# Kernel optimization log

Hardware: AMD Instinct MI355X
Metric: run time of the kernel (lower is better)

The kernel has to match this reference:

```python
"""Hybrid streaming-encoder trunk: 4 interleaved layers alternating between a
multi-scale causal pooling mixer (PoolFormer style, layers 0 and 2) and a chunked
spatial-gating MLP mixer (gMLP style, layers 1 and 3). Every layer is followed by
a 4-head cross-attention into 256 memory tokens and a squared-ReLU channel MLP.
Pre-RMSNorm before every sub-layer, plain residual adds, one final RMSNorm.

Inputs:  x   (BATCH, SEQ, D_MODEL) float32
         mem (BATCH, N_MEM, D_MODEL) float32
         plus per-layer parameters (see setup_inputs)
Output:  (BATCH, SEQ, D_MODEL)
"""
import jax, jax.numpy as jnp
from jax import lax

D_MODEL = 1024
BATCH = 16
SEQ = 4096
DEPTH = 4

CHUNK = 64
N_MIXERS = 2
POOL_WINDOWS = (2, 4, 8, 16)
N_POOL_GROUPS = len(POOL_WINDOWS)
POOL_GROUP_DIM = D_MODEL // N_POOL_GROUPS
SGU_BLOCK = 128
SGU_GROUPS = 4
SGU_DIM = D_MODEL
SGU_GROUP_DIM = SGU_DIM // SGU_GROUPS
N_MEM = 256
MEM_HEADS = 4
MEM_HEAD_DIM = D_MODEL // MEM_HEADS
D_FF = 4 * D_MODEL
EPS = 1e-6
N_A_LAYERS = (DEPTH + 1) // 2
N_B_LAYERS = DEPTH // 2


def rmsnorm(x, g):
    xf = x.astype(jnp.float32)
    y = xf * lax.rsqrt(jnp.mean(xf * xf, axis=-1, keepdims=True) + EPS)
    return (y * g.astype(jnp.float32)).astype(x.dtype)


def layernorm(x, g, b):
    xf = x.astype(jnp.float32)
    mu = jnp.mean(xf, axis=-1, keepdims=True)
    var = jnp.mean(jnp.square(xf - mu), axis=-1, keepdims=True)
    y = (xf - mu) * lax.rsqrt(var + EPS)
    return (y * g.astype(jnp.float32) + b.astype(jnp.float32)).astype(x.dtype)


def pool_mixer(h, w_grp, scale):
    """Multi-scale trailing-mean pooling minus identity, per-group linear map,
    per-channel scale. h: (B,S,D); w_grp: (G,Dg,Dg); scale: (D,)."""
    B, S, D = h.shape
    hf = h.astype(jnp.float32)
    cs = jnp.pad(jnp.cumsum(hf, axis=1), ((0, 0), (1, 0), (0, 0)))
    csg = cs.reshape(B, S + 1, N_POOL_GROUPS, POOL_GROUP_DIM)
    hg = hf.reshape(B, S, N_POOL_GROUPS, POOL_GROUP_DIM)
    t = jnp.arange(S)
    outs = []
    for g, w in enumerate(POOL_WINDOWS):
        c = csg[:, :, g]
        lo = jnp.maximum(t + 1 - w, 0)
        count = jnp.minimum(t + 1, w).astype(jnp.float32)
        mean = (c[:, t + 1] - c[:, lo]) / count[None, :, None]
        outs.append(mean - hg[:, :, g])
    pooled = jnp.stack(outs, axis=2)
    mixed = jnp.einsum('bsgc,gcd->bsgd', pooled, w_grp.astype(jnp.float32)).reshape(B, S, D)
    return (mixed * scale.astype(jnp.float32)).astype(h.dtype)


def sgu_mask():
    """Chunk-causal mask inside a 128-position block: p may read q iff
    chunk(q) <= chunk(p) (diagonal included)."""
    p = jnp.arange(SGU_BLOCK)
    return (p[:, None] // CHUNK) >= (p[None, :] // CHUNK)


def sgu_mixer(h, w_in, ln_g, ln_b, w_s, b_s, w_out):
    """gMLP spatial gating: z = gelu(h W_in) = [u, v]; v = LN(v);
    s = W_s v + b (per head group, within 128-position blocks); out = (u*s) W_out.
    w_in: (D,2*SGU_DIM); w_s: (G,128,128); b_s: (G,128); w_out: (SGU_DIM,D)."""
    B, S, D = h.shape
    z = jax.nn.gelu(h @ w_in)
    u, v = jnp.split(z, 2, axis=-1)
    v = layernorm(v, ln_g, ln_b)
    nblk = S // SGU_BLOCK
    v = v.reshape(B, nblk, SGU_BLOCK, SGU_GROUPS, SGU_GROUP_DIM)
    ws = jnp.where(sgu_mask()[None], w_s, jnp.zeros_like(w_s))
    s = jnp.einsum('gpq,bnqgc->bnpgc', ws, v) + b_s.T[None, None, :, :, None]
    s = s.reshape(B, S, SGU_DIM)
    return (u * s) @ w_out


def mem_attention(h, m, w_q, w_kv, w_o):
    """4-head cross-attention from frames into memory tokens.
    h: (B,S,D); m: (B,N_MEM,D)."""
    B, S, D = h.shape
    q = (h @ w_q).reshape(B, S, MEM_HEADS, MEM_HEAD_DIM)
    k, v = jnp.split(m @ w_kv, 2, axis=-1)
    k = k.reshape(B, N_MEM, MEM_HEADS, MEM_HEAD_DIM)
    v = v.reshape(B, N_MEM, MEM_HEADS, MEM_HEAD_DIM)
    scores = jnp.einsum('bshd,bnhd->bhsn', q, k).astype(jnp.float32) * (MEM_HEAD_DIM ** -0.5)
    p = jax.nn.softmax(scores, axis=-1).astype(v.dtype)
    o = jnp.einsum('bhsn,bnhd->bshd', p, v).reshape(B, S, D)
    return o @ w_o


def squared_relu_mlp(h, w1, w2):
    return jnp.square(jax.nn.relu(h @ w1)) @ w2


def setup_inputs(seed: int = 0) -> dict:
    key = jax.random.key(seed)
    ks = jax.random.split(key, 24)
    f32 = jnp.float32

    def nrm(k, shape, scale):
        return jax.random.normal(k, shape, f32) * scale

    def gain(k, shape):
        return 1.0 + 0.05 * jax.random.normal(k, shape, f32)

    out_scale = 0.5
    return {
        "x": jax.random.normal(ks[0], (BATCH, SEQ, D_MODEL), f32),
        "mem": jax.random.normal(ks[1], (BATCH, N_MEM, D_MODEL), f32),
        "norm_mix_g": gain(ks[2], (DEPTH, D_MODEL)),
        "norm_mem_g": gain(ks[3], (DEPTH, D_MODEL)),
        "norm_memkv_g": gain(ks[4], (DEPTH, D_MODEL)),
        "norm_ffn_g": gain(ks[5], (DEPTH, D_MODEL)),
        "final_norm_g": gain(ks[6], (D_MODEL,)),
        "pool_w": nrm(ks[7], (N_A_LAYERS, N_POOL_GROUPS, POOL_GROUP_DIM, POOL_GROUP_DIM), POOL_GROUP_DIM ** -0.5),
        "pool_scale": 0.5 + 0.05 * jax.random.normal(ks[8], (N_A_LAYERS, D_MODEL), f32),
        "sgu_w_in": nrm(ks[9], (N_B_LAYERS, D_MODEL, 2 * SGU_DIM), D_MODEL ** -0.5),
        "sgu_ln_g": gain(ks[10], (N_B_LAYERS, SGU_DIM)),
        "sgu_ln_b": nrm(ks[11], (N_B_LAYERS, SGU_DIM), 0.02),
        "sgu_w_s": nrm(ks[12], (N_B_LAYERS, SGU_GROUPS, SGU_BLOCK, SGU_BLOCK), 0.5 * SGU_BLOCK ** -0.5),
        "sgu_b_s": gain(ks[13], (N_B_LAYERS, SGU_GROUPS, SGU_BLOCK)),
        "sgu_w_out": nrm(ks[14], (N_B_LAYERS, SGU_DIM, D_MODEL), out_scale * SGU_DIM ** -0.5),
        "mem_w_q": nrm(ks[15], (DEPTH, D_MODEL, D_MODEL), D_MODEL ** -0.5),
        "mem_w_kv": nrm(ks[16], (DEPTH, D_MODEL, 2 * D_MODEL), D_MODEL ** -0.5),
        "mem_w_o": nrm(ks[17], (DEPTH, D_MODEL, D_MODEL), out_scale * D_MODEL ** -0.5),
        "ffn_w1": nrm(ks[18], (DEPTH, D_MODEL, D_FF), D_MODEL ** -0.5),
        "ffn_w2": nrm(ks[19], (DEPTH, D_FF, D_MODEL), out_scale * D_FF ** -0.5),
    }


def reference(x, mem, norm_mix_g, norm_mem_g, norm_memkv_g, norm_ffn_g, final_norm_g,
              pool_w, pool_scale, sgu_w_in, sgu_ln_g, sgu_ln_b, sgu_w_s, sgu_b_s, sgu_w_out,
              mem_w_q, mem_w_kv, mem_w_o, ffn_w1, ffn_w2):
    for i in range(DEPTH):
        h = rmsnorm(x, norm_mix_g[i])
        j = i // N_MIXERS
        if i % N_MIXERS == 0:
            x = x + pool_mixer(h, pool_w[j], pool_scale[j])
        else:
            x = x + sgu_mixer(h, sgu_w_in[j], sgu_ln_g[j], sgu_ln_b[j],
                              sgu_w_s[j], sgu_b_s[j], sgu_w_out[j])
        h = rmsnorm(x, norm_mem_g[i])
        m = rmsnorm(mem, norm_memkv_g[i])
        x = x + mem_attention(h, m, mem_w_q[i], mem_w_kv[i], mem_w_o[i])
        h = rmsnorm(x, norm_ffn_g[i])
        x = x + squared_relu_mlp(h, ffn_w1[i], ffn_w2[i])
    return rmsnorm(x, final_norm_g)
```

## Files before the change

### kernel.hip

```cpp
#include <hip/hip_runtime.h>
#include <hip/hip_cooperative_groups.h>
#include <cstdio>
#include <cstdint>
namespace cg = cooperative_groups;

#ifndef MK_SINGLE
#define MK_SINGLE 1
#endif

#define LAS __attribute__((address_space(3)))
typedef unsigned short bf16_t;
typedef short bf16x8 __attribute__((ext_vector_type(8)));
typedef float f32x4 __attribute__((ext_vector_type(4)));
typedef float f32x2 __attribute__((ext_vector_type(2)));
typedef float f32x16 __attribute__((ext_vector_type(16)));
typedef unsigned u32x4 __attribute__((ext_vector_type(4)));
typedef unsigned u32x2 __attribute__((ext_vector_type(2)));

constexpr int D = 1024, BATCH = 16, SEQ = 4096, DEPTH = 4, FF = 4096, NMEM = 256;
constexpr int M = BATCH * SEQ;
constexpr int MR = BATCH * NMEM;
constexpr float EPS = 1e-6f;
constexpr float QSCALE = 0.0625f * 1.4426950408889634f;

constexpr size_t MiB = 1u << 20;
constexpr size_t WS_H = 0, WS_T1 = 0, WS_O = 128 * MiB, WS_Z = 256 * MiB;
constexpr size_t WS_XB = 512 * MiB;
constexpr size_t WS_KALL = 640 * MiB, WS_VTALL = 672 * MiB, WS_MEMB = 704 * MiB;
constexpr size_t WS_SSQ0 = 712 * MiB, WS_SSQ1 = 716 * MiB, WS_VSTAT = 720 * MiB, WS_RSTDMEM = 728 * MiB;
constexpr size_t WS_CTL = 730 * MiB, CTL_BYTES = 16384;
constexpr size_t WS_WQ = 736 * MiB, WS_WO = 744 * MiB, WS_W1 = 752 * MiB, WS_W2 = 784 * MiB, WS_WK = 816 * MiB, WS_WV = 824 * MiB;
constexpr size_t WS_WIN = 832 * MiB, WS_WOUT = 840 * MiB, WS_PW = 844 * MiB, WS_END = 845 * MiB;

constexpr int LDS_BYTES = 147456;

struct Params {
    const float* in[20];
    float* out;
    unsigned char* ws;
    int ph_lo, ph_hi;
};

__device__ __forceinline__ unsigned cvt_pk_bf16(float lo, float hi) { unsigned r; asm volatile("v_cvt_pk_bf16_f32 %0, %1, %2" : "=v"(r) : "v"(lo), "v"(hi)); return r; }
__device__ __forceinline__ float wave_sum(float v) {
#pragma unroll
    for (int o = 1; o < 64; o <<= 1) v += __shfl_xor(v, o);
    return v;
}
__device__ __forceinline__ float gelu_tanh(float x) {
    const float y = 0.7978845608028654f * (x + 0.044715f * x * x * x);
    const float e = __builtin_amdgcn_exp2f(-2.0f * 1.4426950408889634f * y);
    return x * __builtin_amdgcn_rcpf(1.0f + e);
}

__device__ __forceinline__ int sig23(int r) { return (r & ~12) | ((r & 4) << 1) | ((r & 8) >> 1); }
namespace pg8 {
constexpr int BM = 256, BK = 64, HALF = 128, HTB = HALF * BK * 2, STAGE_BYTES = 8 * HTB, NXCD = 8, WGM = 8;
__host__ __device__ __forceinline__ int lds_byte(int r, int c) { const int st = (r >> 4) * 2 + (c >> 5), rr = r & 15, cc = c & 31, ob = rr * 64 + cc * 2; return st * 1024 + (ob ^ (((ob >> 9) & 1) << 5)); }
__host__ __device__ __forceinline__ void stage_rc(int b, int& R, int& C) { const int st = b / 1024, sb = b % 1024, swz = sb ^ (((sb >> 9) & 1) << 5); R = (st >> 1) * 16 + swz / 64; C = (st & 1) * 32 + (swz % 64) / 2; }
__host__ __device__ __forceinline__ int perm32(int rho) { const int n = rho >> 4, i = rho & 15; return 8 * (i >> 2) + 4 * n + (i & 3); }

struct Unit { int pm, pn; };
struct Gemm { const bf16_t* A; const bf16_t* Bt; int M, N, K, lda, ldb, acol; };

struct StaticOrder {
    int nM, nN, nwg, G, c;
    __device__ void init(int M_, int N_, int G_, int c_) { nM = M_ / BM; nN = N_ / BM; nwg = nM * nN; G = G_; c = c_; }
    __device__ bool next(int i, Unit& u) const {
        const long L = (long)i * G + c; if (L >= nwg) return false;
        int wgid = (int)L; { const int q = nwg / NXCD, r = nwg % NXCD, xcd = wgid % NXCD, off = wgid / NXCD; wgid = (xcd < r ? xcd * (q + 1) : r * (q + 1) + (xcd - r) * q) + off; }
        const int nig = WGM * nN, gid = wgid / nig, fm = gid * WGM, gsz = (nM - fm) < WGM ? (nM - fm) : WGM;
        u.pm = fm + ((wgid % nig) % gsz); u.pn = (wgid % nig) / gsz; return true;
    }
};

__device__ __forceinline__ float rstd_from_slots(const float* ssq, int row, int fq) {
    const f32x4 v = *(const f32x4*)(ssq + (size_t)row * 16 + fq * 4);
    float s = (v[0] + v[1]) + (v[2] + v[3]);
    s += __shfl_xor(s, 16); s += __shfl_xor(s, 32);
    return __builtin_amdgcn_rsqf(s * (1.0f / 1024.0f) + EPS);
}

template <int MODE> struct EpiAct {
    bf16_t* O; int ldc; const float* ssq; float scale; const float* rvec; float* vstat;
    __device__ __forceinline__ void operator()(const f32x4 (&acc)[2][2][4][2], const Unit& u, int wr, int wc, int fr, int fq) const {
        const int row0 = u.pm * BM + wr * 64 + fr, col0 = u.pn * BM + wc * 32 + 8 * fq;
        f32x4 cs[2][2];
        if (MODE == 3) {
#pragma unroll
            for (int bj = 0; bj < 2; ++bj) { cs[bj][0] = *(const f32x4*)(rvec + col0 + bj * HALF); cs[bj][1] = *(const f32x4*)(rvec + col0 + bj * HALF + 4); }
        }
#pragma unroll
        for (int ai = 0; ai < 2; ++ai)
#pragma unroll
            for (int m = 0; m < 4; ++m) {
                const int row = row0 + ai * HALF + m * 16;
                float rs = 1.f;
                if (MODE == 0 || MODE == 1 || MODE == 2) rs = rstd_from_slots(ssq, row, fq);
                if (MODE == 0) rs *= scale;
                if (MODE == 4) rs = rvec[row];
                bf16_t* rowp = O + (size_t)row * ldc + col0;
                if (MODE == 4) { const int b = row >> 8, n = row & 255; rowp = O + ((size_t)(b * 4) << 16) + (sig23(n) << 6); }
                if (MODE == 3) { const int Lh = row >> 8, d = row & 255; rowp = O + ((size_t)((Lh >> 2) * 64 + (Lh & 3)) << 16) + ((d >> 6) << 14) + ((d & 63) << 8); }
                float s1 = 0.f, s2 = 0.f;
#pragma unroll
                for (int bj = 0; bj < 2; ++bj) {
                    f32x4 v0 = acc[ai][bj][m][0] * rs, v1 = acc[ai][bj][m][1] * rs;
                    if (MODE == 3) { v0 = acc[ai][bj][m][0] * cs[bj][0]; v1 = acc[ai][bj][m][1] * cs[bj][1]; }
                    if (MODE == 1) {
#pragma unroll
                        for (int j = 0; j < 4; ++j) { const float a = v0[j] > 0.f ? v0[j] : 0.f, b = v1[j] > 0.f ? v1[j] : 0.f; v0[j] = a * a; v1[j] = b * b; }
                    }
                    if (MODE == 2) {
#pragma unroll
                        for (int j = 0; j < 4; ++j) { v0[j] = gelu_tanh(v0[j]); v1[j] = gelu_tanh(v1[j]); }
#pragma unroll
                        for (int j = 0; j < 4; ++j) { s1 += v0[j] + v1[j]; s2 += v0[j] * v0[j] + v1[j] * v1[j]; }
                    }
                    u32x4 w; w.x = cvt_pk_bf16(v0[0], v0[1]); w.y = cvt_pk_bf16(v0[2], v0[3]); w.z = cvt_pk_bf16(v1[0], v1[1]); w.w = cvt_pk_bf16(v1[2], v1[3]);
                    bf16_t* sp = rowp + bj * HALF;
                    if (MODE == 4) { const int col = col0 + bj * HALF, L = col >> 10, h = (col >> 8) & 3, d = col & 255; sp = rowp + ((size_t)(L * 64 + h) << 16) + ((d >> 6) << 14) + (d & 63); }
                    if (MODE == 3) { const int col = col0 + bj * HALF, b = col >> 8, n = col & 255; sp = rowp + ((size_t)(b * 4) << 16) + n; }
                    __builtin_nontemporal_store(w, (u32x4*)sp);
                }
                if (MODE == 2) {
                    s1 += __shfl_xor(s1, 16); s1 += __shfl_xor(s1, 32); s2 += __shfl_xor(s2, 16); s2 += __shfl_xor(s2, 32);
                    if (u.pn >= 4 && fq == 0) { vstat[(size_t)row * 32 + (u.pn - 4) * 4 + wc] = s1; vstat[(size_t)row * 32 + 16 + (u.pn - 4) * 4 + wc] = s2; }
                }
            }
    }
};
template <bool F32IN> struct EpiResid {
    const float* xin; bf16_t* xb; float* ssq;
    __device__ __forceinline__ void operator()(const f32x4 (&acc)[2][2][4][2], const Unit& u, int wr, int wc, int fr, int fq) const {
        const int row0 = u.pm * BM + wr * 64 + fr, col0 = u.pn * BM + wc * 32 + 8 * fq;
#pragma unroll
        for (int ai = 0; ai < 2; ++ai)
#pragma unroll
            for (int m = 0; m < 4; ++m) {
                const int row = row0 + ai * HALF + m * 16; const size_t off = (size_t)row * D + col0;
                float ss = 0.f;
#pragma unroll
                for (int bj = 0; bj < 2; ++bj) {
                    f32x4 a0, a1;
                    if (F32IN) { a0 = *(const f32x4*)(xin + off + bj * HALF); a1 = *(const f32x4*)(xin + off + bj * HALF + 4); }
                    else { const u32x4 r = *(const u32x4*)(xb + off + bj * HALF);
                        a0 = (f32x4){__uint_as_float(r.x << 16), __uint_as_float(r.x & 0xffff0000u), __uint_as_float(r.y << 16), __uint_as_float(r.y & 0xffff0000u)};
                        a1 = (f32x4){__uint_as_float(r.z << 16), __uint_as_float(r.z & 0xffff0000u), __uint_as_float(r.w << 16), __uint_as_float(r.w & 0xffff0000u)}; }
                    const f32x4 v0 = a0 + acc[ai][bj][m][0], v1 = a1 + acc[ai][bj][m][1];
                    u32x4 w; w.x = cvt_pk_bf16(v0[0], v0[1]); w.y = cvt_pk_bf16(v0[2], v0[3]); w.z = cvt_pk_bf16(v1[0], v1[1]); w.w = cvt_pk_bf16(v1[2], v1[3]);
                    __builtin_nontemporal_store(w, (u32x4*)(xb + off + bj * HALF));
                    const unsigned ww[4] = {w.x, w.y, w.z, w.w};
#pragma unroll
                    for (int j = 0; j < 4; ++j) { const float lo = __uint_as_float(ww[j] << 16), hi = __uint_as_float(ww[j] & 0xffff0000u); ss += lo * lo + hi * hi; }
                }
                ss += __shfl_xor(ss, 16); ss += __shfl_xor(ss, 32);
                if (fq == 0) ssq[(size_t)row * 16 + u.pn * 4 + wc] = ss;
                asm volatile("" ::: "memory");
            }
    }
};

template <class Epi>
__device__ __forceinline__ void gemm_phase(LAS unsigned char* lds, const Gemm g, const StaticOrder& S, const Epi& E) {
    int tid_ = threadIdx.x; asm volatile("" : "+v"(tid_));
    const int tid = tid_, wid = __builtin_amdgcn_readfirstlane(tid >> 6), lane = tid & 63, wr = wid >> 2, wc = wid & 3, fr = lane & 15, fq = lane >> 4;
    const int nt = g.K / BK;
    unsigned voffA[2], voffB[2];
#pragma unroll
    for (int i = 0; i < 2; ++i) { int R, C; stage_rc(tid * 16 + i * 8192, R, C); const int Rb = (R & ~31) + perm32(R & 31);
        voffA[i] = (unsigned)(R * g.lda + C) * 2u; voffB[i] = (unsigned)(Rb * g.ldb + C) * 2u; }
    const size_t kstep = (size_t)(BK * 2);
    const size_t hstepA = (size_t)HALF * g.lda * 2, hstepB = (size_t)HALF * g.ldb * 2;
    const size_t tstepA = 2 * hstepA, tstepB = 2 * hstepB, cstepA = (size_t)g.acol * 2;
    const unsigned ldsw = (unsigned)wid * 1024u;
    const int aoff = lds_byte(wr * 64 + fr, fq * 8), boff = lds_byte(wc * 32 + fr, fq * 8);
#define PG8_SA(b, h) (((b) * 2 + (h)) * HTB)
#define PG8_SB(b, h) ((4 + (b) * 2 + (h)) * HTB)
#define PG8_STAGE(bufoff, gbase, voff) do { _Pragma("unroll") for (int _i = 0; _i < 2; ++_i) \
        __builtin_amdgcn_global_load_lds((const unsigned*)((const char*)(gbase) + (voff)[_i]), (LAS unsigned*)(lds + (bufoff) + ldsw + _i * 8192), 16, 0, 0); } while (0)
#define PG8_LDA(dst, b, h) do { _Pragma("unroll") for (int m = 0; m < 4; ++m) _Pragma("unroll") for (int k = 0; k < 2; ++k) dst[m][k] = *(const LAS bf16x8*)(lds + PG8_SA(b, h) + aoff + m * 2048 + k * 1024); } while (0)
#define PG8_LDB(dst, b, h) do { _Pragma("unroll") for (int n = 0; n < 2; ++n) _Pragma("unroll") for (int k = 0; k < 2; ++k) dst[n][k] = *(const LAS bf16x8*)(lds + PG8_SB(b, h) + boff + n * 2048 + k * 1024); } while (0)
#define PG8_MMA(ai, bj, At, Bt) do { __builtin_amdgcn_s_setprio(1); _Pragma("unroll") for (int m = 0; m < 4; ++m) _Pragma("unroll") for (int n = 0; n < 2; ++n) _Pragma("unroll") for (int k = 0; k < 2; ++k) \
        acc[ai][bj][m][n] = __builtin_amdgcn_mfma_f32_16x16x32_bf16(Bt[n][k], At[m][k], acc[ai][bj][m][n], 0, 0, 0); __builtin_amdgcn_s_setprio(0); } while (0)
#define PG8_WAIT_V(n) asm volatile("s_waitcnt vmcnt(" #n ")" ::: "memory")
#define PG8_WAIT_L(n) asm volatile("s_waitcnt lgkmcnt(" #n ")" ::: "memory")
#define PG8_BAR __builtin_amdgcn_s_barrier()
#define PG8_SCHED __builtin_amdgcn_sched_barrier(0)
    Unit cur, nxt; int ui = 0;
    if (!S.next(0, cur)) return;
    f32x4 acc[2][2][4][2];
#pragma unroll
    for (int a = 0; a < 2; ++a)
#pragma unroll
        for (int b = 0; b < 2; ++b)
#pragma unroll
            for (int m = 0; m < 4; ++m)
#pragma unroll
                for (int n = 0; n < 2; ++n) acc[a][b][m][n] = (f32x4){0.f, 0.f, 0.f, 0.f};
    bf16x8 At[4][2], B0[2][2], B1[2][2];
    const char* cA = (const char*)g.A + (size_t)cur.pm * tstepA + (size_t)cur.pn * cstepA; const char* cB = (const char*)g.Bt + (size_t)cur.pn * tstepB;
    PG8_STAGE(PG8_SB(0, 0), cB, voffB); PG8_STAGE(PG8_SB(0, 1), cB + hstepB, voffB); PG8_STAGE(PG8_SA(0, 0), cA, voffA); PG8_STAGE(PG8_SA(0, 1), cA + hstepA, voffA);
    if (wr == 1) PG8_BAR;
    PG8_WAIT_V(2); PG8_BAR;
    PG8_STAGE(PG8_SB(1, 0), cB + kstep, voffB); PG8_STAGE(PG8_SA(1, 0), cA + kstep, voffA); PG8_STAGE(PG8_SB(1, 1), cB + hstepB + kstep, voffB);
    PG8_WAIT_V(6); PG8_BAR;
    for (;;) {
        const bool has_next = S.next(ui + 1, nxt);
        const char* nA = has_next ? (const char*)g.A + (size_t)nxt.pm * tstepA + (size_t)nxt.pn * cstepA : cA; const char* nB = has_next ? (const char*)g.Bt + (size_t)nxt.pn * tstepB : cB;
        for (int t = 0; t < nt; t += 2) {
            const bool last = (t == nt - 2);
            const char* a1 = cA + (size_t)(t + 1) * kstep;
            const char* a2 = last ? nA : cA + (size_t)(t + 2) * kstep; const char* b2 = last ? nB : cB + (size_t)(t + 2) * kstep;
            const char* a3 = a2 + kstep; const char* b3 = b2 + kstep;
            PG8_LDB(B0, 0, 0); PG8_LDB(B1, 0, 1); PG8_SCHED; PG8_LDA(At, 0, 0); PG8_STAGE(PG8_SA(1, 1), a1 + hstepA, voffA);
            PG8_WAIT_V(8); PG8_WAIT_L(0); PG8_BAR; PG8_MMA(0, 0, At, B0); PG8_MMA(0, 1, At, B1); PG8_BAR; PG8_SCHED;
            PG8_LDA(At, 0, 1); PG8_STAGE(PG8_SB(0, 0), b2, voffB); PG8_STAGE(PG8_SB(0, 1), b2 + hstepB, voffB); PG8_STAGE(PG8_SA(0, 0), a2, voffA);
            PG8_WAIT_V(8); PG8_WAIT_L(0); PG8_BAR; PG8_MMA(1, 0, At, B0); PG8_MMA(1, 1, At, B1); PG8_BAR; PG8_SCHED;
            PG8_LDB(B0, 1, 0); PG8_LDB(B1, 1, 1); PG8_SCHED; PG8_LDA(At, 1, 0); PG8_STAGE(PG8_SA(0, 1), a2 + hstepA, voffA);
            PG8_WAIT_V(8); PG8_WAIT_L(0); PG8_BAR; PG8_MMA(0, 0, At, B0); PG8_MMA(0, 1, At, B1); PG8_BAR; PG8_SCHED;
            PG8_LDA(At, 1, 1); PG8_STAGE(PG8_SB(1, 0), b3, voffB); PG8_STAGE(PG8_SB(1, 1), b3 + hstepB, voffB); PG8_STAGE(PG8_SA(1, 0), a3, voffA);
            PG8_WAIT_V(8); PG8_WAIT_L(0); PG8_BAR; PG8_MMA(1, 0, At, B0); PG8_MMA(1, 1, At, B1); PG8_BAR; PG8_SCHED;
        }
        if (wr == 0) PG8_BAR;
        E(acc, cur, wr, wc, fr, fq);
        if (!has_next) break;
#pragma unroll
        for (int a = 0; a < 2; ++a)
#pragma unroll
            for (int b = 0; b < 2; ++b)
#pragma unroll
                for (int m = 0; m < 4; ++m)
#pragma unroll
                    for (int n = 0; n < 2; ++n) acc[a][b][m][n] = (f32x4){0.f, 0.f, 0.f, 0.f};
        cur = nxt; cA = nA; cB = nB; ++ui;
        if (wr == 1) PG8_BAR;
    }
    PG8_WAIT_V(0);
    PG8_BAR;
#undef PG8_SA
#undef PG8_SB
#undef PG8_STAGE
#undef PG8_LDA
#undef PG8_LDB
#undef PG8_MMA
#undef PG8_WAIT_V
#undef PG8_WAIT_L
#undef PG8_BAR
#undef PG8_SCHED
}
}

struct MatDesc { const float* src; int ldw, K, N; bf16_t* dst; int ldt; const float* ks; const float* ns; };

__device__ __forceinline__ void transpose_item(const MatDesc& d, LAS float* scr, int item, int lane) {
    const int nblk = d.N / 32, kb = item / nblk, nb = item % nblk, k0 = 64 * kb, n0 = 32 * nb;
    const int n4 = lane & 7, rr = lane >> 3;
    f32x4 nsv = (f32x4){1.f, 1.f, 1.f, 1.f};
    if (d.ns) nsv = *(const f32x4*)(d.ns + n0 + 4 * n4);
    f32x4 v[8];
#pragma unroll
    for (int j = 0; j < 8; ++j) v[j] = *(const f32x4*)(d.src + (size_t)(k0 + rr + 8 * j) * d.ldw + n0 + 4 * n4);
#pragma unroll
    for (int j = 0; j < 8; ++j) { const int kk = rr + 8 * j; f32x4 w = v[j] * nsv; if (d.ks) w = w * d.ks[k0 + kk];
        scr[kk * 33 + 4 * n4 + 0] = w[0]; scr[kk * 33 + 4 * n4 + 1] = w[1]; scr[kk * 33 + 4 * n4 + 2] = w[2]; scr[kk * 33 + 4 * n4 + 3] = w[3]; }
    asm volatile("s_waitcnt lgkmcnt(0)" ::: "memory");
    const int c = lane & 7;
#pragma unroll
    for (int j = 0; j < 4; ++j) { const int n = (lane >> 3) + 8 * j; const LAS float* s = scr + (8 * c) * 33 + n;
        u32x4 o; o.x = cvt_pk_bf16(s[0 * 33], s[1 * 33]); o.y = cvt_pk_bf16(s[2 * 33], s[3 * 33]); o.z = cvt_pk_bf16(s[4 * 33], s[5 * 33]); o.w = cvt_pk_bf16(s[6 * 33], s[7 * 33]);
        *(u32x4*)(d.dst + (size_t)(n0 + n) * d.ldt + k0 + 8 * c) = o; }
    asm volatile("s_waitcnt lgkmcnt(0)" ::: "memory");
}

enum { I_X = 0, I_MEM, I_G_MIX, I_G_MEM, I_G_MEMKV, I_G_FFN, I_G_FINAL, I_POOL_W, I_POOL_SCALE, I_SGU_WIN, I_SGU_LNG, I_SGU_LNB, I_SGU_WS, I_SGU_BS, I_SGU_WOUT, I_WQ, I_WKV, I_WO, I_W1, I_W2 };

__device__ __forceinline__ MatDesc get_mat(const Params& P, int id) {
    MatDesc d; d.ks = nullptr; d.ns = nullptr;
    unsigned char* ws = P.ws;
    if (id < 24) {
        const int L = id / 6, t = id % 6;
        if (t == 0)      { d.src = P.in[I_WQ] + (size_t)L * D * D; d.ldw = D; d.K = D; d.N = D; d.dst = (bf16_t*)(ws + WS_WQ) + (size_t)L * D * D; d.ldt = D; d.ks = P.in[I_G_MEM] + L * D; }
        else if (t == 1) { d.src = P.in[I_WKV] + (size_t)L * D * 2 * D; d.ldw = 2 * D; d.K = D; d.N = D; d.dst = (bf16_t*)(ws + WS_WK) + (size_t)L * D * D; d.ldt = D; d.ks = P.in[I_G_MEMKV] + L * D; }
        else if (t == 2) { d.src = P.in[I_WKV] + (size_t)L * D * 2 * D + D; d.ldw = 2 * D; d.K = D; d.N = D; d.dst = (bf16_t*)(ws + WS_WV) + (size_t)L * D * D; d.ldt = D; d.ks = P.in[I_G_MEMKV] + L * D; }
        else if (t == 3) { d.src = P.in[I_WO] + (size_t)L * D * D; d.ldw = D; d.K = D; d.N = D; d.dst = (bf16_t*)(ws + WS_WO) + (size_t)L * D * D; d.ldt = D; }
        else if (t == 4) { d.src = P.in[I_W1] + (size_t)L * D * FF; d.ldw = FF; d.K = D; d.N = FF; d.dst = (bf16_t*)(ws + WS_W1) + (size_t)L * D * FF; d.ldt = D; d.ks = P.in[I_G_FFN] + L * D; }
        else             { d.src = P.in[I_W2] + (size_t)L * D * FF; d.ldw = D; d.K = FF; d.N = D; d.dst = (bf16_t*)(ws + WS_W2) + (size_t)L * D * FF; d.ldt = FF; }
    } else if (id < 28) {
        const int j = (id - 24) >> 1, t = (id - 24) & 1;
        if (t == 0) { d.src = P.in[I_SGU_WIN] + (size_t)j * D * 2 * D; d.ldw = 2 * D; d.K = D; d.N = 2 * D; d.dst = (bf16_t*)(ws + WS_WIN) + (size_t)j * D * 2 * D; d.ldt = D; d.ks = P.in[I_G_MIX] + (2 * j + 1) * D; }
        else        { d.src = P.in[I_SGU_WOUT] + (size_t)j * D * D; d.ldw = D; d.K = D; d.N = D; d.dst = (bf16_t*)(ws + WS_WOUT) + (size_t)j * D * D; d.ldt = D; }
    } else {
        const int jg = id - 28, j = jg >> 2, g = jg & 3;
        d.src = P.in[I_POOL_W] + (size_t)jg * 256 * 256; d.ldw = 256; d.K = 256; d.N = 256; d.dst = (bf16_t*)(ws + WS_PW) + (size_t)jg * 256 * 256; d.ldt = 256;
        d.ks = P.in[I_G_MIX] + (2 * j) * D + g * 256; d.ns = P.in[I_POOL_SCALE] + j * D + g * 256;
    }
    return d;
}
__device__ __forceinline__ int mat_items(int id) {
    if (id < 24) { const int t = id % 6; return (t >= 4) ? 2048 : 512; }
    if (id < 28) return ((id - 24) & 1) ? 512 : 1024;
    return 32;
}

__device__ __forceinline__ void prologue_phase(const Params& P, LAS unsigned char* lds, int G) {
    int tid_ = threadIdx.x; asm volatile("" : "+v"(tid_));
    const int tid = tid_, lane = tid & 63, wave = __builtin_amdgcn_readfirstlane(tid >> 6);
    LAS float* scr = (LAS float*)(lds + wave * 16384);
    const int gw = blockIdx.x * 8 + wave, NGW = G * 8;
    constexpr int NITEMS = 4 * (4 * 512 + 2 * 2048) + 2 * (1024 + 512) + 8 * 32;
    for (int it = gw; it < NITEMS; it += NGW) {
        int r = it, id = 0;
        for (; id < 36; ++id) { const int n = mat_items(id); if (r < n) break; r -= n; }
        const MatDesc d = get_mat(P, id);
        transpose_item(d, scr, r, lane);
    }
    const float* mem = P.in[I_MEM]; bf16_t* memb = (bf16_t*)(P.ws + WS_MEMB); float* rstd_mem = (float*)(P.ws + WS_RSTDMEM);
    for (int r = gw; r < MR; r += NGW) {
        const f32x4* xr = (const f32x4*)(mem + (size_t)r * D) + lane; f32x4 v[4]; float s = 0.f;
#pragma unroll
        for (int j = 0; j < 4; ++j) { v[j] = xr[64 * j]; s += (v[j][0] * v[j][0] + v[j][1] * v[j][1]) + (v[j][2] * v[j][2] + v[j][3] * v[j][3]); }
        s = wave_sum(s);
        if (lane == 0) rstd_mem[r] = 1.0f / sqrtf(s * (1.0f / D) + EPS);
        u32x2* o = (u32x2*)(memb + (size_t)r * D) + lane;
#pragma unroll
        for (int j = 0; j < 4; ++j) { u32x2 w; w.x = cvt_pk_bf16(v[j][0], v[j][1]); w.y = cvt_pk_bf16(v[j][2], v[j][3]); o[64 * j] = w; }
    }
    const float* x = P.in[I_X]; float* ssq0 = (float*)(P.ws + WS_SSQ0);
    for (int r = gw; r < M; r += 2 * NGW) {
        const int r1 = (r + NGW < M) ? r + NGW : r;
        f32x4 va[4], vb[4];
#pragma unroll
        for (int j = 0; j < 4; ++j) { va[j] = ((const f32x4*)(x + (size_t)r * D) + lane)[64 * j]; vb[j] = ((const f32x4*)(x + (size_t)r1 * D) + lane)[64 * j]; }
        float s = 0.f, t = 0.f;
#pragma unroll
        for (int j = 0; j < 4; ++j) { s += (va[j][0] * va[j][0] + va[j][1] * va[j][1]) + (va[j][2] * va[j][2] + va[j][3] * va[j][3]); t += (vb[j][0] * vb[j][0] + vb[j][1] * vb[j][1]) + (vb[j][2] * vb[j][2] + vb[j][3] * vb[j][3]); }
        s = wave_sum(s); t = wave_sum(t);
        if (lane < 16) { ssq0[(size_t)r * 16 + lane] = (lane == 0) ? s : 0.f; if (r1 != r) ssq0[(size_t)r1 * 16 + lane] = (lane == 0) ? t : 0.f; }
    }
}

template <int W>
__device__ __forceinline__ void pool_block(const f32x2 (&prev)[16], const f32x2 (&cur)[16], bool seq_start, bf16_t* outp  ) {
#pragma unroll
    for (int i = 0; i < 16; ++i) {
        f32x2 s = cur[i];
#pragma unroll
        for (int j = 1; j < W; ++j) { s += (i - j >= 0) ? cur[(i - j) & 15] : prev[(16 + i - j) & 15]; }
        float inv = 1.0f / (float)W;
        if (i < W - 1 && seq_start) inv = 1.0f / (float)(i + 1);
        const f32x2 o = s * inv - cur[i];
        *(unsigned*)(outp + (size_t)i * D) = cvt_pk_bf16(o[0], o[1]);
    }
}
template <bool F32IN> __device__ __forceinline__ f32x2 pool_ld(const void* x, size_t idx) {
    if (F32IN) return *(const f32x2*)((const float*)x + idx);
    const unsigned r = *(const unsigned*)((const bf16_t*)x + idx); return (f32x2){__uint_as_float(r << 16), __uint_as_float(r & 0xffff0000u)};
}
template <bool F32IN>
__device__ __forceinline__ void pool_a_phase(LAS unsigned char* lds, const void* x, const float* ssq, bf16_t* PA, int G) {
    LAS float* rs = (LAS float*)lds;
    int tid_ = threadIdx.x; asm volatile("" : "+v"(tid_));
    const int tid = tid_, ch = 2 * tid, group = __builtin_amdgcn_readfirstlane(tid >> 7);
    for (int chunk = blockIdx.x; chunk < M / 64; chunk += G) {
        const int t0 = chunk * 64; const bool sstart = (t0 & (SEQ - 1)) == 0;
        __syncthreads();
        if (tid < 80) {
            float r = 0.f;
            if (!(sstart && tid < 16)) { const f32x4* p = (const f32x4*)(ssq + (size_t)(t0 - 16 + tid) * 16); const f32x4 a = p[0], b = p[1], c = p[2], d = p[3];
                const float s = (((a[0] + a[1]) + (a[2] + a[3])) + ((b[0] + b[1]) + (b[2] + b[3]))) + (((c[0] + c[1]) + (c[2] + c[3])) + ((d[0] + d[1]) + (d[2] + d[3])));
                r = 1.0f / sqrtf(s * (1.0f / D) + EPS); }
            rs[tid] = r;
        }
        __syncthreads();
        f32x2 prev[16], cur[16];
        if (sstart) {
#pragma unroll
            for (int i = 0; i < 16; ++i) prev[i] = (f32x2){0.f, 0.f};
        } else {
#pragma unroll
            for (int i = 0; i < 16; ++i) prev[i] = pool_ld<F32IN>(x, (size_t)(t0 - 16 + i) * D + ch) * rs[i];
        }
        for (int blk = 0; blk < 4; ++blk) {
#pragma unroll
            for (int i = 0; i < 16; ++i) cur[i] = pool_ld<F32IN>(x, (size_t)(t0 + blk * 16 + i) * D + ch) * rs[16 + blk * 16 + i];
            bf16_t* outp = PA + (size_t)(t0 + blk * 16) * D + ch;
            const bool ss = sstart && blk == 0;
            if (group == 0) pool_block<2>(prev, cur, ss, outp);
            else if (group == 1) pool_block<4>(prev, cur, ss, outp);
            else if (group == 2) pool_block<8>(prev, cur, ss, outp);
            else pool_block<16>(prev, cur, ss, outp);
#pragma unroll
            for (int i = 0; i < 16; ++i) prev[i] = cur[i];
        }
    }
}

__device__ __forceinline__ void sgu_spatial_phase(LAS unsigned char* lds, const bf16_t* Z, const float* vstat, const float* wsf, const float* bsf, const float* lng, const float* lnb, bf16_t* T1, int G) {
    constexpr int APITCH = 272;
    LAS unsigned char* Aimg = lds;
    LAS unsigned char* VT = lds + 34816;
    LAS float* mu = (LAS float*)(lds + 34816 + 67584); LAS float* rsd = mu + 128;
    int tid_ = threadIdx.x; asm volatile("" : "+v"(tid_));
    const int tid = tid_, lane = tid & 63, wave = __builtin_amdgcn_readfirstlane(tid >> 6);
    const int g = blockIdx.x & 3;
    bool first = true;
    for (int u = blockIdx.x; u < (M / 128) * 4; u += G) {
        const int nb = u >> 2; const size_t rowb = (size_t)nb * 128;
        __syncthreads();
        if (tid < 128) {
            const f32x4* p = (const f32x4*)(vstat + (rowb + tid) * 32); float s1 = 0.f, s2 = 0.f;
#pragma unroll
            for (int i = 0; i < 4; ++i) { const f32x4 a = p[i], b = p[4 + i]; s1 += (a[0] + a[1]) + (a[2] + a[3]); s2 += (b[0] + b[1]) + (b[2] + b[3]); }
            const float m = s1 * (1.0f / D), var = s2 * (1.0f / D) - m * m;
            mu[tid] = m; rsd[tid] = 1.0f / sqrtf(fmaxf(var, 0.f) + EPS);
        }
        if (first) {
            first = false;
            const float* wg = wsf + (size_t)g * 128 * 128;
#pragma unroll
            for (int i = 0; i < 8; ++i) { const int e = (tid + 512 * i) * 4, p = e >> 7, q = e & 127; f32x4 v = *(const f32x4*)(wg + e);
                if ((p >> 6) < (q >> 6)) v = (f32x4){0.f, 0.f, 0.f, 0.f};
                u32x2 w; w.x = cvt_pk_bf16(v[0], v[1]); w.y = cvt_pk_bf16(v[2], v[3]); *(LAS u32x2*)(Aimg + p * APITCH + q * 2) = w; }
        }
        __syncthreads();
        {
            const int cp = tid & 31, c0 = 8 * cp; float gg[8], bb[8];
#pragma unroll
            for (int e = 0; e < 8; ++e) { gg[e] = lng[g * 256 + c0 + e]; bb[e] = lnb[g * 256 + c0 + e]; }
#pragma unroll 2
            for (int i = 0; i < 8; ++i) {
                const int q = (tid >> 5) + 16 * i;
                const u32x4 raw = *(const u32x4*)(Z + (rowb + q) * 2048 + 1024 + g * 256 + c0);
                const float m = mu[q], r = rsd[q];
                const unsigned wv[4] = {raw.x, raw.y, raw.z, raw.w};
#pragma unroll
                for (int e = 0; e < 8; ++e) {
                    const float v = __uint_as_float((e & 1) ? (wv[e >> 1] & 0xffff0000u) : (wv[e >> 1] << 16));
                    const float y = (v - m) * r * gg[e] + bb[e];
                    const unsigned pk = cvt_pk_bf16(y, y);
                    const int c = c0 + e, chunk = (q >> 3) ^ ((c >> 3) & 15) ^ (c & 7);
                    *(LAS unsigned short*)(VT + c * 256 + chunk * 16 + (q & 7) * 2) = (unsigned short)pk;
                }
            }
        }
        __syncthreads();
        f32x4 acc[2][8];
#pragma unroll
        for (int ct = 0; ct < 2; ++ct)
#pragma unroll
            for (int pt = 0; pt < 8; ++pt) acc[ct][pt] = (f32x4){0.f, 0.f, 0.f, 0.f};
        const int l16 = lane & 15, l4 = lane >> 4;
#pragma unroll
        for (int ks = 0; ks < 4; ++ks) {
            bf16x8 af[2], bfr[8];
#pragma unroll
            for (int ct = 0; ct < 2; ++ct) { const int c = wave * 32 + ct * 16 + l16, chunk = (4 * ks + l4) ^ ((c >> 3) & 15) ^ (c & 7); af[ct] = *(const LAS bf16x8*)(VT + c * 256 + chunk * 16); }
#pragma unroll
            for (int pt = 0; pt < 8; ++pt) bfr[pt] = *(const LAS bf16x8*)(Aimg + (pt * 16 + l16) * APITCH + (32 * ks + 8 * l4) * 2);
#pragma unroll
            for (int ct = 0; ct < 2; ++ct)
#pragma unroll
                for (int pt = 0; pt < 8; ++pt) acc[ct][pt] = __builtin_amdgcn_mfma_f32_16x16x32_bf16(af[ct], bfr[pt], acc[ct][pt], 0, 0, 0);
        }
        u32x4 uu[8];
#pragma unroll
        for (int i = 0; i < 8; ++i) { const int piece = tid + 512 * i; uu[i] = *(const u32x4*)(Z + (rowb + (piece >> 5)) * 2048 + g * 256 + (piece & 31) * 8); }
        __syncthreads();
        LAS unsigned char* SS = VT;
#pragma unroll
        for (int pt = 0; pt < 8; ++pt) {
            const int p = pt * 16 + l16; const float bsv = bsf[g * 128 + p];
#pragma unroll
            for (int ct = 0; ct < 2; ++ct) {
                const f32x4 s = acc[ct][pt] + bsv;
                u32x2 w; w.x = cvt_pk_bf16(s[0], s[1]); w.y = cvt_pk_bf16(s[2], s[3]);
                *(LAS u32x2*)(SS + p * 528 + (wave * 32 + ct * 16 + 4 * l4) * 2) = w;
            }
        }
        __syncthreads();
#pragma unroll
        for (int i = 0; i < 8; ++i) {
            const int piece = tid + 512 * i, p = piece >> 5, part = piece & 31;
            const u32x4 sv = *(const LAS u32x4*)(SS + p * 528 + part * 16);
            const unsigned ua[4] = {uu[i].x, uu[i].y, uu[i].z, uu[i].w}, sa[4] = {sv.x, sv.y, sv.z, sv.w}; unsigned r[4];
#pragma unroll
            for (int e = 0; e < 4; ++e) r[e] = cvt_pk_bf16(__uint_as_float(ua[e] << 16) * __uint_as_float(sa[e] << 16), __uint_as_float(ua[e] & 0xffff0000u) * __uint_as_float(sa[e] & 0xffff0000u));
            u32x4 w; w.x = r[0]; w.y = r[1]; w.z = r[2]; w.w = r[3];
            __builtin_nontemporal_store(w, (u32x4*)(T1 + (rowb + p) * D + g * 256 + part * 8));
        }
    }
}

constexpr int ATT_BUF = 36864;
constexpr int ATT_STG = 2 * ATT_BUF, ATT_STG_W = 32 * 144;

__device__ __forceinline__ void attn_issue(int st, int first_unit, int L, const bf16_t* Q, const bf16_t* Kall, const bf16_t* Vtall, u32x4 (&pre)[4], u32x4 (&qpre)[4], int tid) {
    const int unit = first_unit + (st >> 3), chn = st & 7, pm = unit >> 2, h = unit & 3, b = pm >> 4;
    const int lane = tid & 63, wave = tid >> 6;
    const bf16_t* src = ((chn < 4) ? Kall : Vtall) + ((size_t)((L * 16 + b) * 4 + h) << 16) + (chn & 3) * 16384;
#pragma unroll
    for (int i = 0; i < 4; ++i) pre[i] = *(const u32x4*)(src + (size_t)(tid + 512 * i) * 8);
    if (chn < 4) {
        const bf16_t* qp = Q + (size_t)(pm * 256 + wave * 32 + (lane >> 3)) * D + h * 256 + chn * 64 + (lane & 7) * 8;
#pragma unroll
        for (int j = 0; j < 4; ++j) qpre[j] = *(const u32x4*)(qp + (size_t)(8 * j) * D);
    }
}
__device__ __forceinline__ void attn_commit(int st, LAS unsigned char* lds, const u32x4 (&pre)[4], const u32x4 (&qpre)[4], int tid) {
    LAS unsigned char* buf = lds + (st & 1) * ATT_BUF; const int chn = st & 7;
    const int lane = tid & 63, wave = tid >> 6;
    if (chn < 4) {
#pragma unroll
        for (int i = 0; i < 4; ++i) { const int p = tid + 512 * i, rho = p >> 3, part = p & 7; *(LAS u32x4*)(buf + rho * 144 + part * 16) = pre[i]; }
        LAS unsigned char* stg = lds + ATT_STG + wave * ATT_STG_W;
#pragma unroll
        for (int j = 0; j < 4; ++j) *(LAS u32x4*)(stg + ((lane >> 3) + 8 * j) * 144 + (lane & 7) * 16) = qpre[j];
    } else {
#pragma unroll
        for (int i = 0; i < 4; ++i) { const int p = tid + 512 * i, r = p >> 5, part = p & 31; *(LAS u32x4*)(buf + r * 528 + part * 16) = pre[i]; }
    }
}

__device__ __forceinline__ void attn_phase(LAS unsigned char* lds, const bf16_t* Q, const bf16_t* Kall, const bf16_t* Vtall, bf16_t* O, int L, int G) {
    int tid_ = threadIdx.x; asm volatile("" : "+v"(tid_));
    const int tid = tid_, lane = tid & 63, wave = __builtin_amdgcn_readfirstlane(tid >> 6), l32 = lane & 31, half = lane >> 5;
    const int bx = blockIdx.x, vcu = (G % 8 == 0) ? (bx % 8) * (G / 8) + bx / 8 : bx;
    const int nper = (1024 + G - 1) / G, first_unit = vcu * nper;
    int nunits = 1024 - first_unit; if (nunits > nper) nunits = nper; if (nunits <= 0) return;
    const int nsteps = nunits * 8;
    LAS unsigned char* stg = lds + ATT_STG + wave * ATT_STG_W;
    u32x4 pre[4], qpre[4];
    __syncthreads();
    attn_issue(0, first_unit, L, Q, Kall, Vtall, pre, qpre, tid);
    attn_commit(0, lds, pre, qpre, tid);
    __syncthreads();
    int st = 0;
    for (int ui = 0; ui < nunits; ++ui) {
        const int unit = first_unit + ui, pm = unit >> 2, h = unit & 3;
        f32x16 S[8];
#pragma unroll
        for (int mt = 0; mt < 8; ++mt)
#pragma unroll
            for (int i = 0; i < 16; ++i) S[mt][i] = 0.f;
        for (int kc = 0; kc < 4; ++kc, ++st) {
            if (st + 1 < nsteps) attn_issue(st + 1, first_unit, L, Q, Kall, Vtall, pre, qpre, tid);
            const LAS unsigned char* buf = lds + (st & 1) * ATT_BUF;
#pragma unroll
            for (int ks = 0; ks < 4; ++ks) {
                const bf16x8 qk = *(const LAS bf16x8*)(stg + l32 * 144 + ks * 32 + half * 16);
#pragma unroll
                for (int mh = 0; mh < 2; ++mh) {
                    bf16x8 kf[4];
#pragma unroll
                    for (int mt = 0; mt < 4; ++mt) kf[mt] = *(const LAS bf16x8*)(buf + (32 * (4 * mh + mt) + l32) * 144 + ks * 32 + half * 16);
                    __builtin_amdgcn_sched_barrier(0);
#pragma unroll
                    for (int mt = 0; mt < 4; ++mt) S[4 * mh + mt] = __builtin_amdgcn_mfma_f32_32x32x16_bf16(kf[mt], qk, S[4 * mh + mt], 0, 0, 0);
                    __builtin_amdgcn_sched_barrier(0);
                }
            }
            asm volatile("" ::: "memory");
            if (st + 1 < nsteps) attn_commit(st + 1, lds, pre, qpre, tid);
            asm volatile("s_waitcnt lgkmcnt(0)" ::: "memory"); __builtin_amdgcn_s_barrier(); asm volatile("" ::: "memory");
        }
        float mx = -3.0e38f;
#pragma unroll
        for (int mt = 0; mt < 8; ++mt)
#pragma unroll
            for (int i = 0; i < 16; ++i) mx = fmaxf(mx, S[mt][i]);
        mx = fmaxf(mx, __shfl_xor(mx, 32));
        float lsum = 0.f;
        bf16x8 pf[8][2];
#pragma unroll
        for (int mt = 0; mt < 8; ++mt) {
#pragma unroll
            for (int i = 0; i < 16; ++i) { const float p = __builtin_amdgcn_exp2f(S[mt][i] - mx); S[mt][i] = p; lsum += p; }
#pragma unroll
            for (int s2 = 0; s2 < 2; ++s2) { u32x4 w; w.x = cvt_pk_bf16(S[mt][8 * s2 + 0], S[mt][8 * s2 + 1]); w.y = cvt_pk_bf16(S[mt][8 * s2 + 2], S[mt][8 * s2 + 3]);
                w.z = cvt_pk_bf16(S[mt][8 * s2 + 4], S[mt][8 * s2 + 5]); w.w = cvt_pk_bf16(S[mt][8 * s2 + 6], S[mt][8 * s2 + 7]); pf[mt][s2] = __builtin_bit_cast(bf16x8, w); }
        }
        lsum += __shfl_xor(lsum, 32);
        const float inv = 1.0f / lsum;
        bf16_t* obase = O + (size_t)(pm * 256 + wave * 32 + (lane >> 3)) * D + h * 256 + (lane & 7) * 8;
        for (int vc = 0; vc < 4; ++vc, ++st) {
            if (st + 1 < nsteps) attn_issue(st + 1, first_unit, L, Q, Kall, Vtall, pre, qpre, tid);
            const LAS unsigned char* buf = lds + (st & 1) * ATT_BUF;
            f32x16 o[2];
#pragma unroll
            for (int ht = 0; ht < 2; ++ht)
#pragma unroll
                for (int i = 0; i < 16; ++i) o[ht][i] = 0.f;
#pragma unroll
            for (int mp = 0; mp < 4; ++mp) {
                bf16x8 vf[2][2][2];
#pragma unroll
                for (int mi = 0; mi < 2; ++mi)
#pragma unroll
                    for (int s2 = 0; s2 < 2; ++s2)
#pragma unroll
                        for (int ht = 0; ht < 2; ++ht) vf[mi][s2][ht] = *(const LAS bf16x8*)(buf + (32 * ht + l32) * 528 + (32 * (2 * mp + mi) + 16 * s2 + 8 * half) * 2);
                __builtin_amdgcn_sched_barrier(0);
#pragma unroll
                for (int mi = 0; mi < 2; ++mi)
#pragma unroll
                    for (int s2 = 0; s2 < 2; ++s2)
#pragma unroll
                        for (int ht = 0; ht < 2; ++ht) o[ht] = __builtin_amdgcn_mfma_f32_32x32x16_bf16(vf[mi][s2][ht], pf[2 * mp + mi][s2], o[ht], 0, 0, 0);
                __builtin_amdgcn_sched_barrier(0);
            }
            asm volatile("" ::: "memory");
#pragma unroll
            for (int ht = 0; ht < 2; ++ht)
#pragma unroll
                for (int i4 = 0; i4 < 4; ++i4) {
                    u32x2 w; w.x = cvt_pk_bf16(o[ht][4 * i4 + 0] * inv, o[ht][4 * i4 + 1] * inv); w.y = cvt_pk_bf16(o[ht][4 * i4 + 2] * inv, o[ht][4 * i4 + 3] * inv);
                    *(LAS u32x2*)(stg + l32 * 144 + (ht * 32 + i4 * 8 + half * 4) * 2) = w;
                }
            asm volatile("s_waitcnt lgkmcnt(0)" ::: "memory");
#pragma unroll
            for (int j = 0; j < 4; ++j) {
                const u32x4 v = *(const LAS u32x4*)(stg + ((lane >> 3) + 8 * j) * 144 + (lane & 7) * 16);
                __builtin_nontemporal_store(v, (u32x4*)(obase + (size_t)(8 * j) * D + vc * 64));
            }
            asm volatile("" ::: "memory");
            if (st + 1 < nsteps) attn_commit(st + 1, lds, pre, qpre, tid);
            asm volatile("s_waitcnt lgkmcnt(0)" ::: "memory"); __builtin_amdgcn_s_barrier(); asm volatile("" ::: "memory");
        }
    }
}

__device__ __forceinline__ void final_norm_phase(const bf16_t* xb, float* out, const float* gain, int G) {
    int tid_ = threadIdx.x; asm volatile("" : "+v"(tid_));
    const int tid = tid_, lane = tid & 63, wave = tid >> 6, gw = blockIdx.x * 8 + wave, NGW = G * 8;
    f32x4 gv[4];
#pragma unroll
    for (int j = 0; j < 2; ++j) { gv[2 * j] = *(const f32x4*)(gain + 512 * j + 8 * lane); gv[2 * j + 1] = *(const f32x4*)(gain + 512 * j + 8 * lane + 4); }
    for (int r = gw; r < M; r += NGW) {
        f32x4 v[4]; float s = 0.f;
#pragma unroll
        for (int j = 0; j < 2; ++j) { const u32x4 q = *(const u32x4*)(xb + (size_t)r * D + 512 * j + 8 * lane);
            v[2 * j] = (f32x4){__uint_as_float(q.x << 16), __uint_as_float(q.x & 0xffff0000u), __uint_as_float(q.y << 16), __uint_as_float(q.y & 0xffff0000u)};
            v[2 * j + 1] = (f32x4){__uint_as_float(q.z << 16), __uint_as_float(q.z & 0xffff0000u), __uint_as_float(q.w << 16), __uint_as_float(q.w & 0xffff0000u)}; }
#pragma unroll
        for (int j = 0; j < 4; ++j) s += (v[j][0] * v[j][0] + v[j][1] * v[j][1]) + (v[j][2] * v[j][2] + v[j][3] * v[j][3]);
        s = wave_sum(s);
        const float rs = 1.0f / sqrtf(s * (1.0f / D) + EPS);
#pragma unroll
        for (int j = 0; j < 2; ++j) { *(f32x4*)(out + (size_t)r * D + 512 * j + 8 * lane) = v[2 * j] * rs * gv[2 * j]; *(f32x4*)(out + (size_t)r * D + 512 * j + 8 * lane + 4) = v[2 * j + 1] * rs * gv[2 * j + 1]; }
    }
}

#define XB_TMO      128
#define XB_XCNT(j)  (256  + 64 * (j))
#define XB_XSUB(j)  (1280 + 64 * (j))
#define XB_XGEN(j)  (2304 + 64 * (j))
#define XB_TOP      3328
#define XB_TOPGEN   3392
#define XCD_BAR_WORDS 3456
#define XB_SPIN_CAP (1u << 20)
__device__ __forceinline__ unsigned xb_ld(unsigned* p)              { return __hip_atomic_load(p, __ATOMIC_RELAXED, __HIP_MEMORY_SCOPE_AGENT); }
__device__ __forceinline__ unsigned xb_add(unsigned* p, unsigned v) { return __hip_atomic_fetch_add(p, v, __ATOMIC_RELAXED, __HIP_MEMORY_SCOPE_AGENT); }
__device__ __forceinline__ unsigned xb_xcc_id() { return (unsigned)__builtin_amdgcn_s_getreg((3 << 11) | 20) & 0xFu; }
#define XB_SPIN(cond, bar) do { unsigned _sp = 0; while (cond) { __builtin_amdgcn_s_sleep(1); \
    if ((++_sp & 255u) == 0u) { if (xb_ld(&(bar)[XB_TMO])) break; if (_sp > XB_SPIN_CAP) { atomicAdd(&(bar)[XB_TMO], 1u); break; } } } } while (0)
struct XcdBarrier { unsigned* bar; unsigned x; volatile LAS unsigned* st; };
__device__ __forceinline__ XcdBarrier xcd_barrier_post(unsigned* bar, volatile LAS unsigned* st) {
    XcdBarrier b; b.bar = bar; b.x = xb_xcc_id(); b.st = st;
    if (threadIdx.x == 0) (void)xb_add(&bar[XB_XCNT(b.x)], 1u);
    return b;
}
__device__ __forceinline__ void xcd_barrier_complete(unsigned* bar, unsigned x, unsigned& nloc, unsigned& nx) {
    const unsigned G = gridDim.x * gridDim.y * gridDim.z;
    unsigned sum, cnt, mine, sp = 0u;
    for (;;) {
        sum = 0u; cnt = 0u; mine = 0u;
#pragma unroll
        for (unsigned j = 0; j < 16; ++j) { const unsigned c = xb_ld(&bar[XB_XCNT(j)]); sum += c; cnt += (c > 0u) ? 1u : 0u; mine = (j == x) ? c : mine; }
        if (sum == G) break;
        __builtin_amdgcn_s_sleep(1);
        if ((++sp & 255u) == 0u) { if (xb_ld(&bar[XB_TMO])) break; if (sp > XB_SPIN_CAP) { atomicAdd(&bar[XB_TMO], 1u); break; } }
    }
    nloc = mine > 0u ? mine : 1u; nx = cnt > 0u ? cnt : 1u;
}
__device__ __forceinline__ void xcd_barrier(const XcdBarrier& b) {
    asm volatile("s_waitcnt vmcnt(0)" ::: "memory");
    __syncthreads();
    if (threadIdx.x == 0) {
        unsigned* bar = b.bar;
        __builtin_amdgcn_s_waitcnt(0);
        unsigned nloc = b.st[0], nx = b.st[1];
        if (nloc == 0u) { xcd_barrier_complete(bar, b.x, nloc, nx); b.st[0] = nloc; b.st[1] = nx; }
        const unsigned old = xb_add(&bar[XB_XSUB(b.x)], 1u);
        const unsigned gen = old / nloc;
        if (old + 1u == (gen + 1u) * nloc) {
            __builtin_amdgcn_fence(__ATOMIC_RELEASE, "agent");
            asm volatile("s_waitcnt vmcnt(0)" ::: "memory");
            const unsigned og = xb_add(&bar[XB_TOP], 1u);
            const unsigned tg = og / nx;
            if (og + 1u == (tg + 1u) * nx) xb_add(&bar[XB_TOPGEN], 1u);
            else XB_SPIN(xb_ld(&bar[XB_TOPGEN]) == tg, bar);
            __builtin_amdgcn_fence(__ATOMIC_ACQUIRE, "agent");
            xb_add(&bar[XB_XGEN(b.x)], 1u);
            asm volatile("s_waitcnt vmcnt(0)" ::: "memory");
        } else {
            XB_SPIN(xb_ld(&bar[XB_XGEN(b.x)]) == gen, bar);
            __builtin_amdgcn_fence(__ATOMIC_ACQUIRE, "agent");
            asm volatile("s_waitcnt vmcnt(0)" ::: "memory");
        }
    }
    __syncthreads();
}

constexpr int NPHASES = 35;
__host__ __device__ inline bool phase_empty(int ph) { if (ph < 2 || ph >= 34) return false; const int L = (ph - 2) >> 3, k = (ph - 2) & 7; return k == 2 && (L & 1) == 0; }

__global__ void __launch_bounds__(512, 2) fwd_megakernel(Params P) {
    extern __shared__ __attribute__((aligned(16))) unsigned char lds_raw[];
    LAS unsigned char* lds = (LAS unsigned char*)lds_raw;
    cg::grid_group grid = cg::this_grid();
    const int G = gridDim.x;
    unsigned char* ws = P.ws;
    bf16_t* T1 = (bf16_t*)(ws + WS_T1); bf16_t* OB = (bf16_t*)(ws + WS_O); bf16_t* ZB = (bf16_t*)(ws + WS_Z); bf16_t* HB = (bf16_t*)(ws + WS_H);
    bf16_t* XB = (bf16_t*)(ws + WS_XB); bf16_t* KALL = (bf16_t*)(ws + WS_KALL); bf16_t* VTALL = (bf16_t*)(ws + WS_VTALL); bf16_t* MEMB = (bf16_t*)(ws + WS_MEMB);
    float* SSQ[2] = {(float*)(ws + WS_SSQ0), (float*)(ws + WS_SSQ1)};
    float* VSTAT = (float*)(ws + WS_VSTAT); float* RSTDMEM = (float*)(ws + WS_RSTDMEM);
    volatile LAS unsigned* MISC = (volatile LAS unsigned*)(lds + 131072 + 320);
    if (threadIdx.x < 32) MISC[threadIdx.x] = 0u;
    __syncthreads();
    XcdBarrier bar; bar.bar = (unsigned*)(ws + WS_CTL); bar.x = 0; bar.st = MISC + 8;
    if (P.ph_hi - P.ph_lo > 1) bar = xcd_barrier_post((unsigned*)(ws + WS_CTL), MISC + 8);

    for (int ph = P.ph_lo; ph < P.ph_hi; ++ph) {
        if (phase_empty(ph)) continue;
        if (ph == 0) {
            prologue_phase(P, lds, G);
        } else if (ph == 1) {
            pg8::StaticOrder S; S.init(MR, 4096, G, (int)blockIdx.x);
            { pg8::Gemm g{MEMB, (const bf16_t*)(ws + WS_WK), MR, 4096, D, D, D, 0}; pg8::EpiAct<4> E{KALL, 4096, nullptr, 1.f, RSTDMEM, nullptr}; pg8::gemm_phase(lds, g, S, E); }
            { pg8::Gemm g{(const bf16_t*)(ws + WS_WV), MEMB, 4096, MR, D, D, D, 0}; pg8::EpiAct<3> E{VTALL, 4096, nullptr, 1.f, RSTDMEM, nullptr}; pg8::gemm_phase(lds, g, S, E); }
        } else if (ph == 34) {
            final_norm_phase(XB, P.out, P.in[I_G_FINAL], G);
        } else {
            const int L = (ph - 2) >> 3, k = (ph - 2) & 7, j = L >> 1; const bool odd = (L & 1) != 0;
            if (k == 0) {
                const float* ssq_r = SSQ[(3 * L) & 1];
                if (!odd) { if (L == 0) pool_a_phase<true>(lds, P.in[I_X], ssq_r, T1, G); else pool_a_phase<false>(lds, XB, ssq_r, T1, G); }
                else { pg8::Gemm g{XB, (const bf16_t*)(ws + WS_WIN) + (size_t)j * D * 2 * D, M, 2 * D, D, D, D, 0}; pg8::StaticOrder S; S.init(M, 2 * D, G, (int)blockIdx.x);
                    pg8::EpiAct<2> E{ZB, 2 * D, ssq_r, 1.f, nullptr, VSTAT}; pg8::gemm_phase(lds, g, S, E); }
            } else if (k == 1 && odd) {
                sgu_spatial_phase(lds, ZB, VSTAT, P.in[I_SGU_WS] + (size_t)j * 4 * 128 * 128, P.in[I_SGU_BS] + j * 512, P.in[I_SGU_LNG] + j * D, P.in[I_SGU_LNB] + j * D, T1, G);
            } else if (k == 3) {
                pg8::Gemm g{XB, (const bf16_t*)(ws + WS_WQ) + (size_t)L * D * D, M, D, D, D, D, 0}; pg8::StaticOrder S; S.init(M, D, G, (int)blockIdx.x);
                pg8::EpiAct<0> E{T1, D, SSQ[(3 * L + 1) & 1], QSCALE, nullptr, nullptr}; pg8::gemm_phase(lds, g, S, E);
            } else if (k == 4) {
                attn_phase(lds, T1, KALL, VTALL, OB, L, G);
            } else if (k == 6) {
                pg8::Gemm g{XB, (const bf16_t*)(ws + WS_W1) + (size_t)L * D * FF, M, FF, D, D, D, 0}; pg8::StaticOrder S; S.init(M, FF, G, (int)blockIdx.x);
                pg8::EpiAct<1> E{HB, FF, SSQ[(3 * L + 2) & 1], 1.f, nullptr, nullptr}; pg8::gemm_phase(lds, g, S, E);
            } else {
                pg8::Gemm g; int upd;
                if (k == 1)      { g = pg8::Gemm{T1, (const bf16_t*)(ws + WS_PW) + (size_t)j * 4 * 256 * 256, M, D, 256, D, 256, 256}; upd = 3 * L; }
                else if (k == 2) { g = pg8::Gemm{T1, (const bf16_t*)(ws + WS_WOUT) + (size_t)j * D * D, M, D, D, D, D, 0}; upd = 3 * L; }
                else if (k == 5) { g = pg8::Gemm{OB, (const bf16_t*)(ws + WS_WO) + (size_t)L * D * D, M, D, D, D, D, 0}; upd = 3 * L + 1; }
                else             { g = pg8::Gemm{HB, (const bf16_t*)(ws + WS_W2) + (size_t)L * D * FF, M, D, FF, FF, FF, 0}; upd = 3 * L + 2; }
                pg8::StaticOrder S; S.init(M, D, G, (int)blockIdx.x);
                if (ph == 3) { pg8::EpiResid<true> E{P.in[I_X], XB, SSQ[(upd + 1) & 1]}; pg8::gemm_phase(lds, g, S, E); }
                else { pg8::EpiResid<false> E{nullptr, XB, SSQ[(upd + 1) & 1]}; pg8::gemm_phase(lds, g, S, E); }
            }
        }
        if (ph + 1 < P.ph_hi) { if (ph == 0) grid.sync(); else xcd_barrier(bar); }
    }
}

extern "C" void kernel_launch(void* const* d_in, const int* in_sizes, int n_in, void* d_out, int out_size, void* d_ws, size_t ws_size, hipStream_t stream) {
    static int grid = 0;
    if (grid == 0) {
        if (n_in != 20 || in_sizes[0] != M * D || out_size != M * D || ws_size < WS_END) { fprintf(stderr, "kernel_launch: unexpected shapes (n_in %d, in0 %d, out %d, ws %zu); nothing launched\n", n_in, n_in > 0 ? in_sizes[0] : -1, out_size, ws_size); grid = -1; return; }
        int dev = 0, cus = 0, per_cu = 0;
        if (hipGetDevice(&dev) != hipSuccess || hipDeviceGetAttribute(&cus, hipDeviceAttributeMultiprocessorCount, dev) != hipSuccess) { grid = -1; return; }
        if (hipFuncSetAttribute((const void*)fwd_megakernel, hipFuncAttributeMaxDynamicSharedMemorySize, LDS_BYTES) != hipSuccess) { fprintf(stderr, "kernel_launch: hipFuncSetAttribute failed\n"); grid = -1; return; }
        if (hipOccupancyMaxActiveBlocksPerMultiprocessor(&per_cu, (const void*)fwd_megakernel, 512, LDS_BYTES) != hipSuccess || per_cu < 1) { fprintf(stderr, "kernel_launch: occupancy query gave %d\n", per_cu); per_cu = 1; }
        (void)hipGetLastError();
        grid = cus * per_cu;
        if (grid > 256) grid = 256;
        grid &= ~7;
        if (grid < 8) { grid = -1; return; }
    }
    if (grid < 0) return;
    Params p{};
    for (int i = 0; i < 20; ++i) p.in[i] = (const float*)d_in[i];
    p.out = (float*)d_out; p.ws = (unsigned char*)d_ws;
#if MK_SINGLE
    p.ph_lo = 0; p.ph_hi = NPHASES;
    if (hipMemsetAsync((char*)d_ws + WS_CTL, 0, CTL_BYTES, stream) != hipSuccess) { fprintf(stderr, "kernel_launch: memset failed\n"); return; }
    void* args[] = {&p};
    hipError_t e = hipLaunchCooperativeKernel((const void*)fwd_megakernel, dim3(grid), dim3(512), args, LDS_BYTES, stream);
    if (e != hipSuccess) fprintf(stderr, "kernel_launch: cooperative launch failed: %s (grid %d)\n", hipGetErrorString(e), grid);
#else
    for (int ph = 0; ph < NPHASES; ++ph) {
        if (phase_empty(ph)) continue;
        p.ph_lo = ph; p.ph_hi = ph + 1;
        hipLaunchKernelGGL(fwd_megakernel, dim3(grid), dim3(512), LDS_BYTES, stream, p);
    }
#endif
}
```

Measured before the change: 7.605 ms.

## Fold memory attention into precomposed Q·K and V·Wo matrices with fused softmax epilogue

The cross-attention is reassociated. The query weight (with the norm gain folded in) is multiplied by the per-batch keys into a per-batch D×N_MEM matrix, and the values are multiplied by the output projection into an N_MEM×D matrix. Attention then becomes one GEMM from the token stream with a softmax epilogue, followed by one residual GEMM, which removes the separate Q projection, attention and O-projection passes. K and V are produced by a single merged GEMM. Thread and wave IDs now come from an LDS lookup keyed on the hardware wave ID, and shuffles use ds_bpermute, both aimed at cutting register and SGPR pressure. The per-batch precomposed matrices are recomputed each layer; the risk is that the softmax epilogue needs extra block barriers and LDS reductions.

```diff
diff --git a/kernel.hip b/kernel.hip
--- a/kernel.hip
+++ b/kernel.hip
@@ -26,11 +26,12 @@
 constexpr size_t MiB = 1u << 20;
 constexpr size_t WS_H = 0, WS_T1 = 0, WS_O = 128 * MiB, WS_Z = 256 * MiB;
 constexpr size_t WS_XB = 512 * MiB;
-constexpr size_t WS_KALL = 640 * MiB, WS_VTALL = 672 * MiB, WS_MEMB = 704 * MiB;
+constexpr size_t WS_KVALL = 640 * MiB, WS_MEMB = 704 * MiB;
 constexpr size_t WS_SSQ0 = 712 * MiB, WS_SSQ1 = 716 * MiB, WS_VSTAT = 720 * MiB, WS_RSTDMEM = 728 * MiB;
 constexpr size_t WS_CTL = 730 * MiB, CTL_BYTES = 16384;
 constexpr size_t WS_WQ = 736 * MiB, WS_WO = 744 * MiB, WS_W1 = 752 * MiB, WS_W2 = 784 * MiB, WS_WK = 816 * MiB, WS_WV = 824 * MiB;
-constexpr size_t WS_WIN = 832 * MiB, WS_WOUT = 840 * MiB, WS_PW = 844 * MiB, WS_END = 845 * MiB;
+constexpr size_t WS_WIN = 832 * MiB, WS_WOUT = 840 * MiB, WS_PW = 844 * MiB;
+constexpr size_t WS_MQ = 848 * MiB, WS_VWO = 880 * MiB, WS_END = 912 * MiB;
 
 constexpr int LDS_BYTES = 147456;
 
@@ -41,10 +42,20 @@
     int ph_lo, ph_hi;
 };
 
+extern __shared__ __attribute__((aligned(16))) unsigned char g_lds[];
+constexpr int WIDTAB_OFF = 131072 + 512;
+__device__ __forceinline__ int tid_now() {
+    unsigned m = ~0u; asm volatile("" : "+s"(m));
+    const int lane = (int)__builtin_amdgcn_mbcnt_hi(m, __builtin_amdgcn_mbcnt_lo(m, 0u));
+    const unsigned hw = (unsigned)__builtin_amdgcn_s_getreg((5 << 11) | 4) & 63u;
+    const int wid = __builtin_amdgcn_readfirstlane(((volatile LAS int*)((LAS unsigned char*)g_lds + WIDTAB_OFF))[hw]);
+    return wid * 64 + lane;
+}
 __device__ __forceinline__ unsigned cvt_pk_bf16(float lo, float hi) { unsigned r; asm volatile("v_cvt_pk_bf16_f32 %0, %1, %2" : "=v"(r) : "v"(lo), "v"(hi)); return r; }
-__device__ __forceinline__ float wave_sum(float v) {
-#pragma unroll
-    for (int o = 1; o < 64; o <<= 1) v += __shfl_xor(v, o);
+__device__ __forceinline__ float sx(float v, int o, int lane) { return __builtin_bit_cast(float, __builtin_amdgcn_ds_bpermute((lane ^ o) << 2, __builtin_bit_cast(int, v))); }
+__device__ __forceinline__ float wave_sum(float v, int lane) {
+#pragma unroll
+    for (int o = 1; o < 64; o <<= 1) v += sx(v, o, lane);
     return v;
 }
 __device__ __forceinline__ float gelu_tanh(float x) {
@@ -61,7 +72,17 @@
 __host__ __device__ __forceinline__ int perm32(int rho) { const int n = rho >> 4, i = rho & 15; return 8 * (i >> 2) + 4 * n + (i & 3); }
 
 struct Unit { int pm, pn; };
-struct Gemm { const bf16_t* A; const bf16_t* Bt; int M, N, K, lda, ldb, acol; };
+struct Gemm { const bf16_t* A; const bf16_t* Bt; int M, N, K, lda, ldb; };
+template <int KIND> __device__ __forceinline__ const char* unitA(const Gemm& g, int pm, int pn, size_t tstepA) {
+    size_t off = (size_t)((KIND == 3) ? (pm & 15) : pm) * tstepA;
+    if (KIND == 1) off += (size_t)pn * 512; if (KIND == 3) off += (size_t)(pm >> 4) * 512; if (KIND == 4) off += (size_t)(pn >> 4) * 512;
+    return (const char*)g.A + off;
+}
+template <int KIND> __device__ __forceinline__ const char* unitB(const Gemm& g, int pm, int pn, size_t tstepB) {
+    size_t off = (size_t)((KIND == 4) ? (pn & 15) : pn) * tstepB;
+    if (KIND == 2) off += (size_t)(pm >> 4) * 2097152; if (KIND == 3) off += (size_t)(pm >> 4) * 512; if (KIND == 4) off += (size_t)(pn >> 4) * 512;
+    return (const char*)g.Bt + off;
+}
 
 struct StaticOrder {
     int nM, nN, nwg, G, c;
@@ -74,16 +95,18 @@
     }
 };
 
-__device__ __forceinline__ float rstd_from_slots(const float* ssq, int row, int fq) {
+__device__ __forceinline__ float rstd_from_slots(const float* ssq, int row, int fq, int lane) {
     const f32x4 v = *(const f32x4*)(ssq + (size_t)row * 16 + fq * 4);
     float s = (v[0] + v[1]) + (v[2] + v[3]);
-    s += __shfl_xor(s, 16); s += __shfl_xor(s, 32);
+    s += sx(s, 16, lane); s += sx(s, 32, lane);
     return __builtin_amdgcn_rsqf(s * (1.0f / 1024.0f) + EPS);
 }
 
 template <int MODE> struct EpiAct {
     bf16_t* O; int ldc; const float* ssq; float scale; const float* rvec; float* vstat;
-    __device__ __forceinline__ void operator()(const f32x4 (&acc)[2][2][4][2], const Unit& u, int wr, int wc, int fr, int fq) const {
+    __device__ __forceinline__ void operator()(const f32x4 (&acc)[2][2][4][2], const Unit& u, int, int, int, int) const {
+        int t_ = tid_now(); asm volatile("" : "+v"(t_));
+        const int wid_ = __builtin_amdgcn_readfirstlane(t_ >> 6), wr = wid_ >> 2, wc = wid_ & 3, fr = t_ & 15, fq = (t_ & 63) >> 4;
         const int row0 = u.pm * BM + wr * 64 + fr, col0 = u.pn * BM + wc * 32 + 8 * fq;
         f32x4 cs[2][2];
         if (MODE == 3) {
@@ -96,12 +119,12 @@
             for (int m = 0; m < 4; ++m) {
                 const int row = row0 + ai * HALF + m * 16;
                 float rs = 1.f;
-                if (MODE == 0 || MODE == 1 || MODE == 2) rs = rstd_from_slots(ssq, row, fq);
+                if (MODE == 0 || MODE == 1 || MODE == 2) rs = rstd_from_slots(ssq, row, fq, fq * 16 + fr);
                 if (MODE == 0) rs *= scale;
                 if (MODE == 4) rs = rvec[row];
                 bf16_t* rowp = O + (size_t)row * ldc + col0;
-                if (MODE == 4) { const int b = row >> 8, n = row & 255; rowp = O + ((size_t)(b * 4) << 16) + (sig23(n) << 6); }
-                if (MODE == 3) { const int Lh = row >> 8, d = row & 255; rowp = O + ((size_t)((Lh >> 2) * 64 + (Lh & 3)) << 16) + ((d >> 6) << 14) + ((d & 63) << 8); }
+                if (MODE == 5) { const int rl = row - u.pm * BM; rowp = O + ((size_t)(u.pm & 15) << 20) + (size_t)((u.pm >> 4) * 256 + rl) * 1024 + col0; rs = scale; }
+                if (MODE == 6) { rowp = O + ((size_t)(u.pn & 15) << 20) + (size_t)row * 1024 + (u.pn >> 4) * 256 + (col0 - u.pn * BM); }
                 float s1 = 0.f, s2 = 0.f;
 #pragma unroll
                 for (int bj = 0; bj < 2; ++bj) {
@@ -119,20 +142,78 @@
                     }
                     u32x4 w; w.x = cvt_pk_bf16(v0[0], v0[1]); w.y = cvt_pk_bf16(v0[2], v0[3]); w.z = cvt_pk_bf16(v1[0], v1[1]); w.w = cvt_pk_bf16(v1[2], v1[3]);
                     bf16_t* sp = rowp + bj * HALF;
-                    if (MODE == 4) { const int col = col0 + bj * HALF, L = col >> 10, h = (col >> 8) & 3, d = col & 255; sp = rowp + ((size_t)(L * 64 + h) << 16) + ((d >> 6) << 14) + (d & 63); }
-                    if (MODE == 3) { const int col = col0 + bj * HALF, b = col >> 8, n = col & 255; sp = rowp + ((size_t)(b * 4) << 16) + n; }
                     __builtin_nontemporal_store(w, (u32x4*)sp);
                 }
                 if (MODE == 2) {
-                    s1 += __shfl_xor(s1, 16); s1 += __shfl_xor(s1, 32); s2 += __shfl_xor(s2, 16); s2 += __shfl_xor(s2, 32);
+                    { const int ln = fq * 16 + fr; s1 += sx(s1, 16, ln); s1 += sx(s1, 32, ln); s2 += sx(s2, 16, ln); s2 += sx(s2, 32, ln); }
                     if (u.pn >= 4 && fq == 0) { vstat[(size_t)row * 32 + (u.pn - 4) * 4 + wc] = s1; vstat[(size_t)row * 32 + 16 + (u.pn - 4) * 4 + wc] = s2; }
                 }
             }
     }
 };
+struct EpiSoftmax {
+    bf16_t* O; const float* ssq; LAS float* red;
+    __device__ __forceinline__ void operator()(f32x4 (&acc)[2][2][4][2], const Unit& u, int, int, int, int) const {
+        int t_ = tid_now(); asm volatile("" : "+v"(t_));
+        const int wid_ = __builtin_amdgcn_readfirstlane(t_ >> 6), wr = wid_ >> 2, wc = wid_ & 3, fr = t_ & 15, fq = (t_ & 63) >> 4;
+        const int row0 = u.pm * BM + wr * 64 + fr, col0 = u.pn * BM + wc * 32 + 8 * fq, lane = fq * 16 + fr;
+#pragma unroll
+        for (int ai = 0; ai < 2; ++ai)
+#pragma unroll
+            for (int m = 0; m < 4; ++m) {
+                const int rl = ai * HALF + wr * 64 + m * 16 + fr;
+                const float rs = rstd_from_slots(ssq, u.pm * BM + rl, fq, lane);
+                float mx = -3.0e38f;
+#pragma unroll
+                for (int bj = 0; bj < 2; ++bj)
+#pragma unroll
+                    for (int n = 0; n < 2; ++n) { acc[ai][bj][m][n] = acc[ai][bj][m][n] * rs;
+#pragma unroll
+                        for (int j = 0; j < 4; ++j) mx = fmaxf(mx, acc[ai][bj][m][n][j]); }
+                mx = fmaxf(mx, sx(mx, 16, lane)); mx = fmaxf(mx, sx(mx, 32, lane));
+                if (fq == 0) red[rl * 4 + wc] = mx;
+            }
+        asm volatile("s_waitcnt lgkmcnt(0)" ::: "memory"); __builtin_amdgcn_s_barrier(); asm volatile("" ::: "memory");
+#pragma unroll
+        for (int ai = 0; ai < 2; ++ai)
+#pragma unroll
+            for (int m = 0; m < 4; ++m) {
+                const int rl = ai * HALF + wr * 64 + m * 16 + fr;
+                const f32x4 r4 = *(const LAS f32x4*)(red + rl * 4);
+                const float mx = fmaxf(fmaxf(r4[0], r4[1]), fmaxf(r4[2], r4[3]));
+                float sm = 0.f;
+#pragma unroll
+                for (int bj = 0; bj < 2; ++bj)
+#pragma unroll
+                    for (int n = 0; n < 2; ++n)
+#pragma unroll
+                        for (int j = 0; j < 4; ++j) { const float e = __builtin_amdgcn_exp2f(acc[ai][bj][m][n][j] - mx); acc[ai][bj][m][n][j] = e; sm += e; }
+                sm += sx(sm, 16, lane); sm += sx(sm, 32, lane);
+                if (fq == 0) red[1024 + rl * 4 + wc] = sm;
+            }
+        asm volatile("s_waitcnt lgkmcnt(0)" ::: "memory"); __builtin_amdgcn_s_barrier(); asm volatile("" ::: "memory");
+#pragma unroll
+        for (int ai = 0; ai < 2; ++ai)
+#pragma unroll
+            for (int m = 0; m < 4; ++m) {
+                const int rl = ai * HALF + wr * 64 + m * 16 + fr;
+                const f32x4 r4 = *(const LAS f32x4*)(red + 1024 + rl * 4);
+                const float inv = 1.0f / ((r4[0] + r4[1]) + (r4[2] + r4[3]));
+                bf16_t* rowp = O + (size_t)(row0 + ai * HALF + m * 16) * D + col0;
+#pragma unroll
+                for (int bj = 0; bj < 2; ++bj) {
+                    const f32x4 v0 = acc[ai][bj][m][0] * inv, v1 = acc[ai][bj][m][1] * inv;
+                    u32x4 w; w.x = cvt_pk_bf16(v0[0], v0[1]); w.y = cvt_pk_bf16(v0[2], v0[3]); w.z = cvt_pk_bf16(v1[0], v1[1]); w.w = cvt_pk_bf16(v1[2], v1[3]);
+                    __builtin_nontemporal_store(w, (u32x4*)(rowp + bj * HALF));
+                }
+            }
+    }
+};
 template <bool F32IN> struct EpiResid {
     const float* xin; bf16_t* xb; float* ssq;
-    __device__ __forceinline__ void operator()(const f32x4 (&acc)[2][2][4][2], const Unit& u, int wr, int wc, int fr, int fq) const {
+    __device__ __forceinline__ void operator()(const f32x4 (&acc)[2][2][4][2], const Unit& u, int, int, int, int) const {
+        int t_ = tid_now(); asm volatile("" : "+v"(t_));
+        const int wid_ = __builtin_amdgcn_readfirstlane(t_ >> 6), wr = wid_ >> 2, wc = wid_ & 3, fr = t_ & 15, fq = (t_ & 63) >> 4;
         const int row0 = u.pm * BM + wr * 64 + fr, col0 = u.pn * BM + wc * 32 + 8 * fq;
 #pragma unroll
         for (int ai = 0; ai < 2; ++ai)
@@ -154,16 +235,16 @@
 #pragma unroll
                     for (int j = 0; j < 4; ++j) { const float lo = __uint_as_float(ww[j] << 16), hi = __uint_as_float(ww[j] & 0xffff0000u); ss += lo * lo + hi * hi; }
                 }
-                ss += __shfl_xor(ss, 16); ss += __shfl_xor(ss, 32);
+                { const int ln = fq * 16 + fr; ss += sx(ss, 16, ln); ss += sx(ss, 32, ln); }
                 if (fq == 0) ssq[(size_t)row * 16 + u.pn * 4 + wc] = ss;
                 asm volatile("" ::: "memory");
             }
     }
 };
 
-template <class Epi>
+template <int KIND, class Epi>
 __device__ __forceinline__ void gemm_phase(LAS unsigned char* lds, const Gemm g, const StaticOrder& S, const Epi& E) {
-    int tid_ = threadIdx.x; asm volatile("" : "+v"(tid_));
+    int tid_ = tid_now(); asm volatile("" : "+v"(tid_));
     const int tid = tid_, wid = __builtin_amdgcn_readfirstlane(tid >> 6), lane = tid & 63, wr = wid >> 2, wc = wid & 3, fr = lane & 15, fq = lane >> 4;
     const int nt = g.K / BK;
     unsigned voffA[2], voffB[2];
@@ -172,7 +253,7 @@
         voffA[i] = (unsigned)(R * g.lda + C) * 2u; voffB[i] = (unsigned)(Rb * g.ldb + C) * 2u; }
     const size_t kstep = (size_t)(BK * 2);
     const size_t hstepA = (size_t)HALF * g.lda * 2, hstepB = (size_t)HALF * g.ldb * 2;
-    const size_t tstepA = 2 * hstepA, tstepB = 2 * hstepB, cstepA = (size_t)g.acol * 2;
+    const size_t tstepA = 2 * hstepA, tstepB = 2 * hstepB;
     const unsigned ldsw = (unsigned)wid * 1024u;
     const int aoff = lds_byte(wr * 64 + fr, fq * 8), boff = lds_byte(wc * 32 + fr, fq * 8);
 #define PG8_SA(b, h) (((b) * 2 + (h)) * HTB)
@@ -199,7 +280,7 @@
 #pragma unroll
                 for (int n = 0; n < 2; ++n) acc[a][b][m][n] = (f32x4){0.f, 0.f, 0.f, 0.f};
     bf16x8 At[4][2], B0[2][2], B1[2][2];
-    const char* cA = (const char*)g.A + (size_t)cur.pm * tstepA + (size_t)cur.pn * cstepA; const char* cB = (const char*)g.Bt + (size_t)cur.pn * tstepB;
+    const char* cA = unitA<KIND>(g, cur.pm, cur.pn, tstepA); const char* cB = unitB<KIND>(g, cur.pm, cur.pn, tstepB);
     PG8_STAGE(PG8_SB(0, 0), cB, voffB); PG8_STAGE(PG8_SB(0, 1), cB + hstepB, voffB); PG8_STAGE(PG8_SA(0, 0), cA, voffA); PG8_STAGE(PG8_SA(0, 1), cA + hstepA, voffA);
     if (wr == 1) PG8_BAR;
     PG8_WAIT_V(2); PG8_BAR;
@@ -207,7 +288,7 @@
     PG8_WAIT_V(6); PG8_BAR;
     for (;;) {
         const bool has_next = S.next(ui + 1, nxt);
-        const char* nA = has_next ? (const char*)g.A + (size_t)nxt.pm * tstepA + (size_t)nxt.pn * cstepA : cA; const char* nB = has_next ? (const char*)g.Bt + (size_t)nxt.pn * tstepB : cB;
+        const char* nA = has_next ? unitA<KIND>(g, nxt.pm, nxt.pn, tstepA) : cA; const char* nB = has_next ? unitB<KIND>(g, nxt.pm, nxt.pn, tstepB) : cB;
         for (int t = 0; t < nt; t += 2) {
             const bool last = (t == nt - 2);
             const char* a1 = cA + (size_t)(t + 1) * kstep;
@@ -298,29 +379,33 @@
     return d;
 }
 __device__ __forceinline__ int mat_items(int id) {
-    if (id < 24) { const int t = id % 6; return (t >= 4) ? 2048 : 512; }
+    if (id < 24) { const int t = id % 6; return (t == 0) ? 0 : ((t >= 4) ? 2048 : 512); }
     if (id < 28) return ((id - 24) & 1) ? 512 : 1024;
     return 32;
 }
 
 __device__ __forceinline__ void prologue_phase(const Params& P, LAS unsigned char* lds, int G) {
-    int tid_ = threadIdx.x; asm volatile("" : "+v"(tid_));
+    int tid_ = tid_now(); asm volatile("" : "+v"(tid_));
     const int tid = tid_, lane = tid & 63, wave = __builtin_amdgcn_readfirstlane(tid >> 6);
     LAS float* scr = (LAS float*)(lds + wave * 16384);
     const int gw = blockIdx.x * 8 + wave, NGW = G * 8;
-    constexpr int NITEMS = 4 * (4 * 512 + 2 * 2048) + 2 * (1024 + 512) + 8 * 32;
+    constexpr int NITEMS = 4 * (3 * 512 + 2 * 2048) + 2 * (1024 + 512) + 8 * 32;
     for (int it = gw; it < NITEMS; it += NGW) {
         int r = it, id = 0;
         for (; id < 36; ++id) { const int n = mat_items(id); if (r < n) break; r -= n; }
         const MatDesc d = get_mat(P, id);
         transpose_item(d, scr, r, lane);
     }
+    { const float* wq = P.in[I_WQ]; const float* gq = P.in[I_G_MEM]; bf16_t* wqb = (bf16_t*)(P.ws + WS_WQ);
+      for (int r = gw; r < DEPTH * D; r += NGW) { const float gk = gq[r]; const f32x4* xr = (const f32x4*)(wq + (size_t)r * D) + lane; u32x2* o = (u32x2*)(wqb + (size_t)r * D) + lane;
+#pragma unroll
+        for (int j = 0; j < 4; ++j) { const f32x4 v = xr[64 * j] * gk; u32x2 w; w.x = cvt_pk_bf16(v[0], v[1]); w.y = cvt_pk_bf16(v[2], v[3]); o[64 * j] = w; } } }
     const float* mem = P.in[I_MEM]; bf16_t* memb = (bf16_t*)(P.ws + WS_MEMB); float* rstd_mem = (float*)(P.ws + WS_RSTDMEM);
     for (int r = gw; r < MR; r += NGW) {
         const f32x4* xr = (const f32x4*)(mem + (size_t)r * D) + lane; f32x4 v[4]; float s = 0.f;
 #pragma unroll
         for (int j = 0; j < 4; ++j) { v[j] = xr[64 * j]; s += (v[j][0] * v[j][0] + v[j][1] * v[j][1]) + (v[j][2] * v[j][2] + v[j][3] * v[j][3]); }
-        s = wave_sum(s);
+        s = wave_sum(s, lane);
         if (lane == 0) rstd_mem[r] = 1.0f / sqrtf(s * (1.0f / D) + EPS);
         u32x2* o = (u32x2*)(memb + (size_t)r * D) + lane;
 #pragma unroll
@@ -335,7 +420,7 @@
         float s = 0.f, t = 0.f;
 #pragma unroll
         for (int j = 0; j < 4; ++j) { s += (va[j][0] * va[j][0] + va[j][1] * va[j][1]) + (va[j][2] * va[j][2] + va[j][3] * va[j][3]); t += (vb[j][0] * vb[j][0] + vb[j][1] * vb[j][1]) + (vb[j][2] * vb[j][2] + vb[j][3] * vb[j][3]); }
-        s = wave_sum(s); t = wave_sum(t);
+        s = wave_sum(s, lane); t = wave_sum(t, lane);
         if (lane < 16) { ssq0[(size_t)r * 16 + lane] = (lane == 0) ? s : 0.f; if (r1 != r) ssq0[(size_t)r1 * 16 + lane] = (lane == 0) ? t : 0.f; }
     }
 }
@@ -360,7 +445,7 @@
 template <bool F32IN>
 __device__ __forceinline__ void pool_a_phase(LAS unsigned char* lds, const void* x, const float* ssq, bf16_t* PA, int G) {
     LAS float* rs = (LAS float*)lds;
-    int tid_ = threadIdx.x; asm volatile("" : "+v"(tid_));
+    int tid_ = tid_now(); asm volatile("" : "+v"(tid_));
     const int tid = tid_, ch = 2 * tid, group = __builtin_amdgcn_readfirstlane(tid >> 7);
     for (int chunk = blockIdx.x; chunk < M / 64; chunk += G) {
         const int t0 = chunk * 64; const bool sstart = (t0 & (SEQ - 1)) == 0;
@@ -401,7 +486,7 @@
     LAS unsigned char* Aimg = lds;
     LAS unsigned char* VT = lds + 34816;
     LAS float* mu = (LAS float*)(lds + 34816 + 67584); LAS float* rsd = mu + 128;
-    int tid_ = threadIdx.x; asm volatile("" : "+v"(tid_));
+    int tid_ = tid_now(); asm volatile("" : "+v"(tid_));
     const int tid = tid_, lane = tid & 63, wave = __builtin_amdgcn_readfirstlane(tid >> 6);
     const int g = blockIdx.x & 3;
     bool first = true;
@@ -492,146 +577,8 @@
     }
 }
 
-constexpr int ATT_BUF = 36864;
-constexpr int ATT_STG = 2 * ATT_BUF, ATT_STG_W = 32 * 144;
-
-__device__ __forceinline__ void attn_issue(int st, int first_unit, int L, const bf16_t* Q, const bf16_t* Kall, const bf16_t* Vtall, u32x4 (&pre)[4], u32x4 (&qpre)[4], int tid) {
-    const int unit = first_unit + (st >> 3), chn = st & 7, pm = unit >> 2, h = unit & 3, b = pm >> 4;
-    const int lane = tid & 63, wave = tid >> 6;
-    const bf16_t* src = ((chn < 4) ? Kall : Vtall) + ((size_t)((L * 16 + b) * 4 + h) << 16) + (chn & 3) * 16384;
-#pragma unroll
-    for (int i = 0; i < 4; ++i) pre[i] = *(const u32x4*)(src + (size_t)(tid + 512 * i) * 8);
-    if (chn < 4) {
-        const bf16_t* qp = Q + (size_t)(pm * 256 + wave * 32 + (lane >> 3)) * D + h * 256 + chn * 64 + (lane & 7) * 8;
-#pragma unroll
-        for (int j = 0; j < 4; ++j) qpre[j] = *(const u32x4*)(qp + (size_t)(8 * j) * D);
-    }
-}
-__device__ __forceinline__ void attn_commit(int st, LAS unsigned char* lds, const u32x4 (&pre)[4], const u32x4 (&qpre)[4], int tid) {
-    LAS unsigned char* buf = lds + (st & 1) * ATT_BUF; const int chn = st & 7;
-    const int lane = tid & 63, wave = tid >> 6;
-    if (chn < 4) {
-#pragma unroll
-        for (int i = 0; i < 4; ++i) { const int p = tid + 512 * i, rho = p >> 3, part = p & 7; *(LAS u32x4*)(buf + rho * 144 + part * 16) = pre[i]; }
-        LAS unsigned char* stg = lds + ATT_STG + wave * ATT_STG_W;
-#pragma unroll
-        for (int j = 0; j < 4; ++j) *(LAS u32x4*)(stg + ((lane >> 3) + 8 * j) * 144 + (lane & 7) * 16) = qpre[j];
-    } else {
-#pragma unroll
-        for (int i = 0; i < 4; ++i) { const int p = tid + 512 * i, r = p >> 5, part = p & 31; *(LAS u32x4*)(buf + r * 528 + part * 16) = pre[i]; }
-    }
-}
-
-__device__ __forceinline__ void attn_phase(LAS unsigned char* lds, const bf16_t* Q, const bf16_t* Kall, const bf16_t* Vtall, bf16_t* O, int L, int G) {
-    int tid_ = threadIdx.x; asm volatile("" : "+v"(tid_));
-    const int tid = tid_, lane = tid & 63, wave = __builtin_amdgcn_readfirstlane(tid >> 6), l32 = lane & 31, half = lane >> 5;
-    const int bx = blockIdx.x, vcu = (G % 8 == 0) ? (bx % 8) * (G / 8) + bx / 8 : bx;
-    const int nper = (1024 + G - 1) / G, first_unit = vcu * nper;
-    int nunits = 1024 - first_unit; if (nunits > nper) nunits = nper; if (nunits <= 0) return;
-    const int nsteps = nunits * 8;
-    LAS unsigned char* stg = lds + ATT_STG + wave * ATT_STG_W;
-    u32x4 pre[4], qpre[4];
-    __syncthreads();
-    attn_issue(0, first_unit, L, Q, Kall, Vtall, pre, qpre, tid);
-    attn_commit(0, lds, pre, qpre, tid);
-    __syncthreads();
-    int st = 0;
-    for (int ui = 0; ui < nunits; ++ui) {
-        const int unit = first_unit + ui, pm = unit >> 2, h = unit & 3;
-        f32x16 S[8];
-#pragma unroll
-        for (int mt = 0; mt < 8; ++mt)
-#pragma unroll
-            for (int i = 0; i < 16; ++i) S[mt][i] = 0.f;
-        for (int kc = 0; kc < 4; ++kc, ++st) {
-            if (st + 1 < nsteps) attn_issue(st + 1, first_unit, L, Q, Kall, Vtall, pre, qpre, tid);
-            const LAS unsigned char* buf = lds + (st & 1) * ATT_BUF;
-#pragma unroll
-            for (int ks = 0; ks < 4; ++ks) {
-                const bf16x8 qk = *(const LAS bf16x8*)(stg + l32 * 144 + ks * 32 + half * 16);
-#pragma unroll
-                for (int mh = 0; mh < 2; ++mh) {
-                    bf16x8 kf[4];
-#pragma unroll
-                    for (int mt = 0; mt < 4; ++mt) kf[mt] = *(const LAS bf16x8*)(buf + (32 * (4 * mh + mt) + l32) * 144 + ks * 32 + half * 16);
-                    __builtin_amdgcn_sched_barrier(0);
-#pragma unroll
-                    for (int mt = 0; mt < 4; ++mt) S[4 * mh + mt] = __builtin_amdgcn_mfma_f32_32x32x16_bf16(kf[mt], qk, S[4 * mh + mt], 0, 0, 0);
-                    __builtin_amdgcn_sched_barrier(0);
-                }
-            }
-            asm volatile("" ::: "memory");
-            if (st + 1 < nsteps) attn_commit(st + 1, lds, pre, qpre, tid);
-            asm volatile("s_waitcnt lgkmcnt(0)" ::: "memory"); __builtin_amdgcn_s_barrier(); asm volatile("" ::: "memory");
-        }
-        float mx = -3.0e38f;
-#pragma unroll
-        for (int mt = 0; mt < 8; ++mt)
-#pragma unroll
-            for (int i = 0; i < 16; ++i) mx = fmaxf(mx, S[mt][i]);
-        mx = fmaxf(mx, __shfl_xor(mx, 32));
-        float lsum = 0.f;
-        bf16x8 pf[8][2];
-#pragma unroll
-        for (int mt = 0; mt < 8; ++mt) {
-#pragma unroll
-            for (int i = 0; i < 16; ++i) { const float p = __builtin_amdgcn_exp2f(S[mt][i] - mx); S[mt][i] = p; lsum += p; }
-#pragma unroll
-            for (int s2 = 0; s2 < 2; ++s2) { u32x4 w; w.x = cvt_pk_bf16(S[mt][8 * s2 + 0], S[mt][8 * s2 + 1]); w.y = cvt_pk_bf16(S[mt][8 * s2 + 2], S[mt][8 * s2 + 3]);
-                w.z = cvt_pk_bf16(S[mt][8 * s2 + 4], S[mt][8 * s2 + 5]); w.w = cvt_pk_bf16(S[mt][8 * s2 + 6], S[mt][8 * s2 + 7]); pf[mt][s2] = __builtin_bit_cast(bf16x8, w); }
-        }
-        lsum += __shfl_xor(lsum, 32);
-        const float inv = 1.0f / lsum;
-        bf16_t* obase = O + (size_t)(pm * 256 + wave * 32 + (lane >> 3)) * D + h * 256 + (lane & 7) * 8;
-        for (int vc = 0; vc < 4; ++vc, ++st) {
-            if (st + 1 < nsteps) attn_issue(st + 1, first_unit, L, Q, Kall, Vtall, pre, qpre, tid);
-            const LAS unsigned char* buf = lds + (st & 1) * ATT_BUF;
-            f32x16 o[2];
-#pragma unroll
-            for (int ht = 0; ht < 2; ++ht)
-#pragma unroll
-                for (int i = 0; i < 16; ++i) o[ht][i] = 0.f;
-#pragma unroll
-            for (int mp = 0; mp < 4; ++mp) {
-                bf16x8 vf[2][2][2];
-#pragma unroll
-                for (int mi = 0; mi < 2; ++mi)
-#pragma unroll
-                    for (int s2 = 0; s2 < 2; ++s2)
-#pragma unroll
-                        for (int ht = 0; ht < 2; ++ht) vf[mi][s2][ht] = *(const LAS bf16x8*)(buf + (32 * ht + l32) * 528 + (32 * (2 * mp + mi) + 16 * s2 + 8 * half) * 2);
-                __builtin_amdgcn_sched_barrier(0);
-#pragma unroll
-                for (int mi = 0; mi < 2; ++mi)
-#pragma unroll
-                    for (int s2 = 0; s2 < 2; ++s2)
-#pragma unroll
-                        for (int ht = 0; ht < 2; ++ht) o[ht] = __builtin_amdgcn_mfma_f32_32x32x16_bf16(vf[mi][s2][ht], pf[2 * mp + mi][s2], o[ht], 0, 0, 0);
-                __builtin_amdgcn_sched_barrier(0);
-            }
-            asm volatile("" ::: "memory");
-#pragma unroll
-            for (int ht = 0; ht < 2; ++ht)
-#pragma unroll
-                for (int i4 = 0; i4 < 4; ++i4) {
-                    u32x2 w; w.x = cvt_pk_bf16(o[ht][4 * i4 + 0] * inv, o[ht][4 * i4 + 1] * inv); w.y = cvt_pk_bf16(o[ht][4 * i4 + 2] * inv, o[ht][4 * i4 + 3] * inv);
-                    *(LAS u32x2*)(stg + l32 * 144 + (ht * 32 + i4 * 8 + half * 4) * 2) = w;
-                }
-            asm volatile("s_waitcnt lgkmcnt(0)" ::: "memory");
-#pragma unroll
-            for (int j = 0; j < 4; ++j) {
-                const u32x4 v = *(const LAS u32x4*)(stg + ((lane >> 3) + 8 * j) * 144 + (lane & 7) * 16);
-                __builtin_nontemporal_store(v, (u32x4*)(obase + (size_t)(8 * j) * D + vc * 64));
-            }
-            asm volatile("" ::: "memory");
-            if (st + 1 < nsteps) attn_commit(st + 1, lds, pre, qpre, tid);
-            asm volatile("s_waitcnt lgkmcnt(0)" ::: "memory"); __builtin_amdgcn_s_barrier(); asm volatile("" ::: "memory");
-        }
-    }
-}
-
 __device__ __forceinline__ void final_norm_phase(const bf16_t* xb, float* out, const float* gain, int G) {
-    int tid_ = threadIdx.x; asm volatile("" : "+v"(tid_));
+    int tid_ = tid_now(); asm volatile("" : "+v"(tid_));
     const int tid = tid_, lane = tid & 63, wave = tid >> 6, gw = blockIdx.x * 8 + wave, NGW = G * 8;
     f32x4 gv[4];
 #pragma unroll
@@ -644,7 +591,7 @@
             v[2 * j + 1] = (f32x4){__uint_as_float(q.z << 16), __uint_as_float(q.z & 0xffff0000u), __uint_as_float(q.w << 16), __uint_as_float(q.w & 0xffff0000u)}; }
 #pragma unroll
         for (int j = 0; j < 4; ++j) s += (v[j][0] * v[j][0] + v[j][1] * v[j][1]) + (v[j][2] * v[j][2] + v[j][3] * v[j][3]);
-        s = wave_sum(s);
+        s = wave_sum(s, lane);
         const float rs = 1.0f / sqrtf(s * (1.0f / D) + EPS);
 #pragma unroll
         for (int j = 0; j < 2; ++j) { *(f32x4*)(out + (size_t)r * D + 512 * j + 8 * lane) = v[2 * j] * rs * gv[2 * j]; *(f32x4*)(out + (size_t)r * D + 512 * j + 8 * lane + 4) = v[2 * j + 1] * rs * gv[2 * j + 1]; }
@@ -667,7 +614,7 @@
 struct XcdBarrier { unsigned* bar; unsigned x; volatile LAS unsigned* st; };
 __device__ __forceinline__ XcdBarrier xcd_barrier_post(unsigned* bar, volatile LAS unsigned* st) {
     XcdBarrier b; b.bar = bar; b.x = xb_xcc_id(); b.st = st;
-    if (threadIdx.x == 0) (void)xb_add(&bar[XB_XCNT(b.x)], 1u);
+    if (tid_now() == 0) (void)xb_add(&bar[XB_XCNT(b.x)], 1u);
     return b;
 }
 __device__ __forceinline__ void xcd_barrier_complete(unsigned* bar, unsigned x, unsigned& nloc, unsigned& nx) {
@@ -686,7 +633,7 @@
 __device__ __forceinline__ void xcd_barrier(const XcdBarrier& b) {
     asm volatile("s_waitcnt vmcnt(0)" ::: "memory");
     __syncthreads();
-    if (threadIdx.x == 0) {
+    if (tid_now() == 0) {
         unsigned* bar = b.bar;
         __builtin_amdgcn_s_waitcnt(0);
         unsigned nloc = b.st[0], nx = b.st[1];
@@ -713,63 +660,75 @@
 }
 
 constexpr int NPHASES = 35;
-__host__ __device__ inline bool phase_empty(int ph) { if (ph < 2 || ph >= 34) return false; const int L = (ph - 2) >> 3, k = (ph - 2) & 7; return k == 2 && (L & 1) == 0; }
+__host__ __device__ inline bool phase_empty(int ph) { if (ph < 2 || ph >= 34) return false; const int L = (ph - 2) >> 3, k = (ph - 2) & 7; return (k == 2 && (L & 1) == 0) || k == 4; }
 
 __global__ void __launch_bounds__(512, 2) fwd_megakernel(Params P) {
     extern __shared__ __attribute__((aligned(16))) unsigned char lds_raw[];
     LAS unsigned char* lds = (LAS unsigned char*)lds_raw;
     cg::grid_group grid = cg::this_grid();
     const int G = gridDim.x;
-    unsigned char* ws = P.ws;
-    bf16_t* T1 = (bf16_t*)(ws + WS_T1); bf16_t* OB = (bf16_t*)(ws + WS_O); bf16_t* ZB = (bf16_t*)(ws + WS_Z); bf16_t* HB = (bf16_t*)(ws + WS_H);
-    bf16_t* XB = (bf16_t*)(ws + WS_XB); bf16_t* KALL = (bf16_t*)(ws + WS_KALL); bf16_t* VTALL = (bf16_t*)(ws + WS_VTALL); bf16_t* MEMB = (bf16_t*)(ws + WS_MEMB);
-    float* SSQ[2] = {(float*)(ws + WS_SSQ0), (float*)(ws + WS_SSQ1)};
-    float* VSTAT = (float*)(ws + WS_VSTAT); float* RSTDMEM = (float*)(ws + WS_RSTDMEM);
+    typedef const Params __attribute__((address_space(4))) CParams;
     volatile LAS unsigned* MISC = (volatile LAS unsigned*)(lds + 131072 + 320);
-    if (threadIdx.x < 32) MISC[threadIdx.x] = 0u;
+    { const int t0 = threadIdx.x;
+      if ((t0 & 63) == 0) ((volatile LAS int*)(lds + WIDTAB_OFF))[(unsigned)__builtin_amdgcn_s_getreg((5 << 11) | 4) & 63u] = t0 >> 6;
+      if (t0 < 32) MISC[t0] = 0u; }
     __syncthreads();
-    XcdBarrier bar; bar.bar = (unsigned*)(ws + WS_CTL); bar.x = 0; bar.st = MISC + 8;
-    if (P.ph_hi - P.ph_lo > 1) bar = xcd_barrier_post((unsigned*)(ws + WS_CTL), MISC + 8);
-
-    for (int ph = P.ph_lo; ph < P.ph_hi; ++ph) {
+    const int ph_lo = P.ph_lo, ph_hi = P.ph_hi;
+    XcdBarrier bar; bar.bar = (unsigned*)(P.ws + WS_CTL); bar.x = 0; bar.st = MISC + 8;
+    if (ph_hi - ph_lo > 1) bar = xcd_barrier_post((unsigned*)(P.ws + WS_CTL), MISC + 8);
+
+    for (int ph = ph_lo; ph < ph_hi; ++ph) {
+        const CParams* KP = (const CParams*)__builtin_amdgcn_kernarg_segment_ptr(); asm volatile("" : "+s"(KP));
+        unsigned char* ws = KP->ws;
+        bf16_t* T1 = (bf16_t*)(ws + WS_T1); bf16_t* ZB = (bf16_t*)(ws + WS_Z); bf16_t* HB = (bf16_t*)(ws + WS_H);
+        bf16_t* XB = (bf16_t*)(ws + WS_XB); bf16_t* KVALL = (bf16_t*)(ws + WS_KVALL); bf16_t* MEMB = (bf16_t*)(ws + WS_MEMB); bf16_t* MQ = (bf16_t*)(ws + WS_MQ); bf16_t* VWO = (bf16_t*)(ws + WS_VWO);
+        float* SSQ[2] = {(float*)(ws + WS_SSQ0), (float*)(ws + WS_SSQ1)};
+        float* VSTAT = (float*)(ws + WS_VSTAT); float* RSTDMEM = (float*)(ws + WS_RSTDMEM);
         if (phase_empty(ph)) continue;
         if (ph == 0) {
-            prologue_phase(P, lds, G);
+            { Params Pl; for (int i = 0; i < 20; ++i) Pl.in[i] = KP->in[i]; Pl.out = KP->out; Pl.ws = ws; Pl.ph_lo = 0; Pl.ph_hi = 0; prologue_phase(Pl, lds, G); }
         } else if (ph == 1) {
-            pg8::StaticOrder S; S.init(MR, 4096, G, (int)blockIdx.x);
-            { pg8::Gemm g{MEMB, (const bf16_t*)(ws + WS_WK), MR, 4096, D, D, D, 0}; pg8::EpiAct<4> E{KALL, 4096, nullptr, 1.f, RSTDMEM, nullptr}; pg8::gemm_phase(lds, g, S, E); }
-            { pg8::Gemm g{(const bf16_t*)(ws + WS_WV), MEMB, 4096, MR, D, D, D, 0}; pg8::EpiAct<3> E{VTALL, 4096, nullptr, 1.f, RSTDMEM, nullptr}; pg8::gemm_phase(lds, g, S, E); }
+            pg8::StaticOrder S; S.init(MR, 8192, G, (int)blockIdx.x);
+            pg8::Gemm g{MEMB, (const bf16_t*)(ws + WS_WK), MR, 8192, D, D, D}; pg8::EpiAct<4> E{KVALL, 8192, nullptr, 1.f, RSTDMEM, nullptr}; pg8::gemm_phase<0>(lds, g, S, E);
         } else if (ph == 34) {
-            final_norm_phase(XB, P.out, P.in[I_G_FINAL], G);
+            final_norm_phase(XB, KP->out, KP->in[I_G_FINAL], G);
         } else {
             const int L = (ph - 2) >> 3, k = (ph - 2) & 7, j = L >> 1; const bool odd = (L & 1) != 0;
             if (k == 0) {
                 const float* ssq_r = SSQ[(3 * L) & 1];
-                if (!odd) { if (L == 0) pool_a_phase<true>(lds, P.in[I_X], ssq_r, T1, G); else pool_a_phase<false>(lds, XB, ssq_r, T1, G); }
-                else { pg8::Gemm g{XB, (const bf16_t*)(ws + WS_WIN) + (size_t)j * D * 2 * D, M, 2 * D, D, D, D, 0}; pg8::StaticOrder S; S.init(M, 2 * D, G, (int)blockIdx.x);
-                    pg8::EpiAct<2> E{ZB, 2 * D, ssq_r, 1.f, nullptr, VSTAT}; pg8::gemm_phase(lds, g, S, E); }
+                if (!odd) { if (L == 0) pool_a_phase<true>(lds, KP->in[I_X], ssq_r, T1, G); else pool_a_phase<false>(lds, XB, ssq_r, T1, G); }
+                else { pg8::Gemm g{XB, (const bf16_t*)(ws + WS_WIN) + (size_t)j * D * 2 * D, M, 2 * D, D, D, D}; pg8::StaticOrder S; S.init(M, 2 * D, G, (int)blockIdx.x);
+                    pg8::EpiAct<2> E{ZB, 2 * D, ssq_r, 1.f, nullptr, VSTAT}; pg8::gemm_phase<0>(lds, g, S, E); }
+                __syncthreads();
+                { pg8::Gemm g{KVALL + L * 1024, (const bf16_t*)(ws + WS_WQ) + (size_t)L * D * D, 4 * MR, D, 256, 8192, D}; pg8::StaticOrder S; S.init(4 * MR, D, G, (int)blockIdx.x);
+                  pg8::EpiAct<5> E{MQ, D, nullptr, QSCALE, nullptr, nullptr}; pg8::gemm_phase<3>(lds, g, S, E); }
+                { pg8::Gemm g{(const bf16_t*)(ws + WS_WO) + (size_t)L * D * D, KVALL + 4096 + L * 1024, D, 4 * MR, 256, D, 8192}; pg8::StaticOrder S; S.init(D, 4 * MR, G, (int)blockIdx.x);
+                  pg8::EpiAct<6> E{VWO, D, nullptr, 1.f, nullptr, nullptr}; pg8::gemm_phase<4>(lds, g, S, E); }
             } else if (k == 1 && odd) {
-                sgu_spatial_phase(lds, ZB, VSTAT, P.in[I_SGU_WS] + (size_t)j * 4 * 128 * 128, P.in[I_SGU_BS] + j * 512, P.in[I_SGU_LNG] + j * D, P.in[I_SGU_LNB] + j * D, T1, G);
+                sgu_spatial_phase(lds, ZB, VSTAT, KP->in[I_SGU_WS] + (size_t)j * 4 * 128 * 128, KP->in[I_SGU_BS] + j * 512, KP->in[I_SGU_LNG] + j * D, KP->in[I_SGU_LNB] + j * D, T1, G);
             } else if (k == 3) {
-                pg8::Gemm g{XB, (const bf16_t*)(ws + WS_WQ) + (size_t)L * D * D, M, D, D, D, D, 0}; pg8::StaticOrder S; S.init(M, D, G, (int)blockIdx.x);
-                pg8::EpiAct<0> E{T1, D, SSQ[(3 * L + 1) & 1], QSCALE, nullptr, nullptr}; pg8::gemm_phase(lds, g, S, E);
-            } else if (k == 4) {
-                attn_phase(lds, T1, KALL, VTALL, OB, L, G);
+                pg8::Gemm g{XB, MQ, M, D, D, D, D}; pg8::StaticOrder S; S.init(M, D, G, (int)blockIdx.x);
+                pg8::EpiSoftmax E{T1, SSQ[(3 * L + 1) & 1], (LAS float*)(lds + 131072 + 1024)}; pg8::gemm_phase<2>(lds, g, S, E);
             } else if (k == 6) {
-                pg8::Gemm g{XB, (const bf16_t*)(ws + WS_W1) + (size_t)L * D * FF, M, FF, D, D, D, 0}; pg8::StaticOrder S; S.init(M, FF, G, (int)blockIdx.x);
-                pg8::EpiAct<1> E{HB, FF, SSQ[(3 * L + 2) & 1], 1.f, nullptr, nullptr}; pg8::gemm_phase(lds, g, S, E);
+                pg8::Gemm g{XB, (const bf16_t*)(ws + WS_W1) + (size_t)L * D * FF, M, FF, D, D, D}; pg8::StaticOrder S; S.init(M, FF, G, (int)blockIdx.x);
+                pg8::EpiAct<1> E{HB, FF, SSQ[(3 * L + 2) & 1], 1.f, nullptr, nullptr}; pg8::gemm_phase<0>(lds, g, S, E);
             } else {
-                pg8::Gemm g; int upd;
-                if (k == 1)      { g = pg8::Gemm{T1, (const bf16_t*)(ws + WS_PW) + (size_t)j * 4 * 256 * 256, M, D, 256, D, 256, 256}; upd = 3 * L; }
-                else if (k == 2) { g = pg8::Gemm{T1, (const bf16_t*)(ws + WS_WOUT) + (size_t)j * D * D, M, D, D, D, D, 0}; upd = 3 * L; }
-                else if (k == 5) { g = pg8::Gemm{OB, (const bf16_t*)(ws + WS_WO) + (size_t)L * D * D, M, D, D, D, D, 0}; upd = 3 * L + 1; }
-                else             { g = pg8::Gemm{HB, (const bf16_t*)(ws + WS_W2) + (size_t)L * D * FF, M, D, FF, FF, FF, 0}; upd = 3 * L + 2; }
                 pg8::StaticOrder S; S.init(M, D, G, (int)blockIdx.x);
-                if (ph == 3) { pg8::EpiResid<true> E{P.in[I_X], XB, SSQ[(upd + 1) & 1]}; pg8::gemm_phase(lds, g, S, E); }
-                else { pg8::EpiResid<false> E{nullptr, XB, SSQ[(upd + 1) & 1]}; pg8::gemm_phase(lds, g, S, E); }
+                if (k == 1) {
+                    pg8::Gemm g{T1, (const bf16_t*)(ws + WS_PW) + (size_t)j * 4 * 256 * 256, M, D, 256, D, 256};
+                    if (L == 0) { pg8::EpiResid<true> E{KP->in[I_X], XB, SSQ[(3 * L + 1) & 1]}; pg8::gemm_phase<1>(lds, g, S, E); }
+                    else { pg8::EpiResid<false> E{nullptr, XB, SSQ[(3 * L + 1) & 1]}; pg8::gemm_phase<1>(lds, g, S, E); }
+                } else if (k == 5) {
+                    pg8::Gemm g{T1, VWO, M, D, D, D, D}; pg8::EpiResid<false> E{nullptr, XB, SSQ[(3 * L + 2) & 1]}; pg8::gemm_phase<2>(lds, g, S, E);
+                } else {
+                    pg8::Gemm g; int upd;
+                    if (k == 2) { g = pg8::Gemm{T1, (const bf16_t*)(ws + WS_WOUT) + (size_t)j * D * D, M, D, D, D, D}; upd = 3 * L; }
+                    else        { g = pg8::Gemm{HB, (const bf16_t*)(ws + WS_W2) + (size_t)L * D * FF, M, D, FF, FF, FF}; upd = 3 * L + 2; }
+                    pg8::EpiResid<false> E{nullptr, XB, SSQ[(upd + 1) & 1]}; pg8::gemm_phase<0>(lds, g, S, E);
+                }
             }
         }
-        if (ph + 1 < P.ph_hi) { if (ph == 0) grid.sync(); else xcd_barrier(bar); }
+        if (ph + 1 < ph_hi) { if (ph == 0) grid.sync(); else xcd_barrier(bar); }
     }
 }
 
```

Result: faster. 7.428 ms (-2.3%).
